# Optimization experiments

Measured on AMD Instinct MI355X. Metric: run time of the kernel, lower is better.

## Reference

```python
"""One inference step of a hybrid decoder trunk with parallel head groups (Hymba-style).

Each layer: adaLN(c)-modulated RMSNorm -> ONE combined input projection whose columns
are partitioned into [pool group u (POOL_WIDTH) | retention q | k | v | gate (RET_WIDTH each)].
Mixer A: causal multi-scale pooling over four channel groups (trailing windows 2,4,8,16,
cumulative-sum form, mean minus the token itself, per-group linear map, per-channel scale).
Mixer B: multi-scale retention (per-head decay gamma_h, rotary rotation of q/k,
chunkwise-recurrent form with per-token causal decay mask, per-head group norm, swish gate).
Both outputs are concatenated and sent through ONE output projection, gated residual add.
Then adaLN-modulated RMSNorm -> gated MLP whose gate branch passes a causal depthwise
conv (width 3) before SiLU -> gated residual add. Final RMSNorm.

Inputs:
  x_prompt (BATCH, SEQ, D_MODEL), x_sample (DEC_BATCH, DEC_SEQ, D_MODEL)
  c_prompt (BATCH, D_MODEL), c_sample (DEC_BATCH, D_MODEL)
  state_pool (DEPTH, DEC_BATCH, POOL_BUF, POOL_WIDTH)       last 15 pooling-input rows
  state_ret  (DEPTH, DEC_BATCH, RET_HEADS, RET_HEAD_DIM, RET_HEAD_DIM)  retention matrix state
  state_conv (DEPTH, DEC_BATCH, CONV_W-1, D_FF)             last 2 up-projected gate rows
  weights (leading DEPTH axis except g_final)
Output tuple:
  (y_prompt (BATCH, SEQ, D_MODEL),
   y_sample (DEC_BATCH, DEC_SEQ, D_MODEL),
   new_pool_prompt (DEPTH, BATCH, POOL_BUF, POOL_WIDTH),
   new_ret_prompt  (DEPTH, BATCH, RET_HEADS, RET_HEAD_DIM, RET_HEAD_DIM),
   new_conv_prompt (DEPTH, BATCH, CONV_W-1, D_FF),
   new_pool_sample (DEPTH, DEC_BATCH, POOL_BUF, POOL_WIDTH),
   new_ret_sample  (DEPTH, DEC_BATCH, RET_HEADS, RET_HEAD_DIM, RET_HEAD_DIM),
   new_conv_sample (DEPTH, DEC_BATCH, CONV_W-1, D_FF))
"""
import jax, jax.numpy as jnp
from jax import lax

D_MODEL = 1024
BATCH = 8
SEQ = 2048
DEPTH = 1
DEC_BATCH = 128
DEC_SEQ = 1
PAST_LEN = 16384

MIX_WIDTH = D_MODEL
POOL_WIDTH = MIX_WIDTH // 4
POOL_WINDOWS = (2, 4, 8, 16)
POOL_GROUPS = len(POOL_WINDOWS)
POOL_GROUP_DIM = POOL_WIDTH // POOL_GROUPS
POOL_BUF = max(POOL_WINDOWS) - 1
RET_WIDTH = MIX_WIDTH - POOL_WIDTH
RET_HEAD_DIM = 128
RET_HEADS = RET_WIDTH // RET_HEAD_DIM
RET_CHUNK = 128
ROPE_BASE = 10000.0
D_FF = ((8 * D_MODEL // 3 + 127) // 128) * 128
CONV_W = 3
N_MOD = 6
IN_COLS = POOL_WIDTH + 4 * RET_WIDTH
EPS = 1e-6
F32 = jnp.float32


def rmsnorm(x, g):
    xf = x.astype(F32)
    y = xf * lax.rsqrt(jnp.mean(xf * xf, axis=-1, keepdims=True) + EPS)
    return (y * g.astype(F32)).astype(x.dtype)


def rope(x, pos):
    half = x.shape[-1] // 2
    inv = ROPE_BASE ** (-jnp.arange(half, dtype=F32) / half)
    ang = pos.astype(F32)[:, None] * inv[None, :]
    cos, sin = jnp.cos(ang), jnp.sin(ang)
    x1, x2 = x[..., :half], x[..., half:]
    return jnp.concatenate([x1 * cos - x2 * sin, x1 * sin + x2 * cos], axis=-1)


def ret_log_gammas():
    return jnp.log(1.0 - jnp.exp2(-5.0 - jnp.arange(RET_HEADS, dtype=F32)))


def pool_mix(u_ext, pos0, w_pool, ls_pool):
    B = u_ext.shape[0]
    L = u_ext.shape[1] - POOL_BUF
    uf = u_ext.astype(F32)
    cs = jnp.concatenate([jnp.zeros_like(uf[:, :1]), jnp.cumsum(uf, axis=1)], axis=1)
    hi = POOL_BUF + 1 + jnp.arange(L)
    pos = pos0 + jnp.arange(L)
    u_new = uf[:, POOL_BUF:]
    outs = []
    for g, w in enumerate(POOL_WINDOWS):
        lo_c, hi_c = g * POOL_GROUP_DIM, (g + 1) * POOL_GROUP_DIM
        csg = cs[:, :, lo_c:hi_c]
        s = csg[:, hi] - csg[:, hi - w]
        cnt = jnp.minimum(w, pos + 1).astype(F32)
        outs.append(s / cnt[None, :, None] - u_new[:, :, lo_c:hi_c])
    p = jnp.stack(outs, axis=2)
    y = jnp.einsum('blgc,gcd->blgd', p, w_pool.astype(F32)).reshape(B, L, POOL_WIDTH)
    return y * ls_pool.astype(F32)


def retention(q, k, v, s0):
    B, H, L, d = q.shape
    C = RET_CHUNK if L % RET_CHUNK == 0 else L
    NC = L // C
    lg = ret_log_gammas()
    j = jnp.arange(C, dtype=F32)
    diff = j[:, None] - j[None, :]
    mask = jnp.where(diff >= 0, jnp.exp(lg[:, None, None] * jnp.maximum(diff, 0.0)), 0.0)
    q_dec = jnp.exp(lg[:, None] * (j + 1.0))[None, :, :, None]
    k_dec = jnp.exp(lg[:, None] * (C - 1.0 - j))[None, :, :, None]
    chunk_dec = jnp.exp(lg * C)[None, :, None, None]

    def step(s, qkv):
        qc, kc, vc = qkv
        att = jnp.einsum('bhid,bhjd->bhij', qc, kc) * mask
        o = (jnp.einsum('bhij,bhjd->bhid', att, vc)
             + jnp.einsum('bhik,bhkv->bhiv', qc, s) * q_dec)
        s_new = s * chunk_dec + jnp.einsum('bhjk,bhjv->bhkv', kc * k_dec, vc)
        return s_new, o

    split = lambda t: jnp.moveaxis(t.reshape(B, H, NC, C, d), 2, 0)
    s_fin, o = lax.scan(step, s0, (split(q), split(k), split(v)))
    o = jnp.moveaxis(o, 0, 2).reshape(B, H, L, d)
    return o, s_fin


def block(x, c, pool_prev, ret_prev, conv_prev, pos0,
          g_mix, g_ffn, w_ada, b_ada, w_in, w_pool, ls_pool, w_out,
          w_ffn_in, conv_w, conv_b, w_ffn_out):
    B, L, _ = x.shape
    mod = (jax.nn.silu(c.astype(F32)) @ w_ada + b_ada).reshape(B, N_MOD, 1, D_MODEL)
    sh_m, sc_m, gt_m, sh_f, sc_f, gt_f = (mod[:, i] for i in range(N_MOD))

    h = rmsnorm(x, g_mix) * (1.0 + sc_m) + sh_m
    z = h @ w_in
    P, R = POOL_WIDTH, RET_WIDTH
    u, q, k, v, gate = jnp.split(z, [P, P + R, P + 2 * R, P + 3 * R], axis=-1)

    u_ext = jnp.concatenate([pool_prev.astype(u.dtype), u], axis=1)
    pool_out = pool_mix(u_ext, pos0, w_pool, ls_pool)

    heads = lambda t: t.reshape(B, L, RET_HEADS, RET_HEAD_DIM).transpose(0, 2, 1, 3).astype(F32)
    pos = pos0 + jnp.arange(L)
    qh = rope(heads(q), pos)
    kh = rope(heads(k), pos) * (RET_HEAD_DIM ** -0.5)
    o, s_new = retention(qh, kh, heads(v), ret_prev.astype(F32))
    mu = jnp.mean(o, axis=-1, keepdims=True)
    var = jnp.mean(jnp.square(o - mu), axis=-1, keepdims=True)
    o = ((o - mu) * lax.rsqrt(var + EPS)).transpose(0, 2, 1, 3).reshape(B, L, RET_WIDTH)
    ret_out = jax.nn.silu(gate.astype(F32)) * o

    mix = jnp.concatenate([pool_out, ret_out], axis=-1) @ w_out
    x = x + gt_m * mix

    h = rmsnorm(x, g_ffn) * (1.0 + sc_f) + sh_f
    a, b = jnp.split(h @ w_ffn_in, [D_FF], axis=-1)
    a_ext = jnp.concatenate([conv_prev.astype(a.dtype), a], axis=1)
    acc = a_ext[:, 0:L] * conv_w[0]
    for i in range(1, CONV_W):
        acc = acc + a_ext[:, i:i + L] * conv_w[i]
    f = (jax.nn.silu(acc + conv_b) * b) @ w_ffn_out
    x = x + gt_f * f
    return x, u_ext[:, -POOL_BUF:], s_new, a_ext[:, -(CONV_W - 1):]


def setup_inputs(seed: int = 0) -> dict:
    key = jax.random.key(seed)
    ks = jax.random.split(key, 24)
    n = lambda k, s, scale: jax.random.normal(k, s, F32) * scale
    return {
        "x_prompt": n(ks[0], (BATCH, SEQ, D_MODEL), 1.0),
        "x_sample": n(ks[1], (DEC_BATCH, DEC_SEQ, D_MODEL), 1.0),
        "c_prompt": n(ks[2], (BATCH, D_MODEL), 1.0),
        "c_sample": n(ks[3], (DEC_BATCH, D_MODEL), 1.0),
        "state_pool": n(ks[4], (DEPTH, DEC_BATCH, POOL_BUF, POOL_WIDTH), 1.0),
        "state_ret": n(ks[5], (DEPTH, DEC_BATCH, RET_HEADS, RET_HEAD_DIM, RET_HEAD_DIM), 0.5),
        "state_conv": n(ks[6], (DEPTH, DEC_BATCH, CONV_W - 1, D_FF), 1.0),
        "g_mix": 1.0 + n(ks[7], (DEPTH, D_MODEL), 0.05),
        "g_ffn": 1.0 + n(ks[8], (DEPTH, D_MODEL), 0.05),
        "w_ada": n(ks[9], (DEPTH, D_MODEL, N_MOD * D_MODEL), 0.5 * D_MODEL ** -0.5),
        "b_ada": n(ks[10], (DEPTH, N_MOD * D_MODEL), 0.01),
        "w_in": n(ks[11], (DEPTH, D_MODEL, IN_COLS), D_MODEL ** -0.5),
        "w_pool": n(ks[12], (DEPTH, POOL_GROUPS, POOL_GROUP_DIM, POOL_GROUP_DIM), POOL_GROUP_DIM ** -0.5),
        "ls_pool": 1.0 + n(ks[13], (DEPTH, POOL_WIDTH), 0.1),
        "w_out": n(ks[14], (DEPTH, MIX_WIDTH, D_MODEL), MIX_WIDTH ** -0.5),
        "w_ffn_in": n(ks[15], (DEPTH, D_MODEL, 2 * D_FF), D_MODEL ** -0.5),
        "conv_w": n(ks[16], (DEPTH, CONV_W, D_FF), CONV_W ** -0.5),
        "conv_b": n(ks[17], (DEPTH, D_FF), 0.01),
        "w_ffn_out": n(ks[18], (DEPTH, D_FF, D_MODEL), D_FF ** -0.5),
        "g_final": 1.0 + n(ks[19], (D_MODEL,), 0.05),
    }


def reference(x_prompt, x_sample, c_prompt, c_sample, state_pool, state_ret, state_conv,
              g_mix, g_ffn, w_ada, b_ada, w_in, w_pool, ls_pool, w_out,
              w_ffn_in, conv_w, conv_b, w_ffn_out, g_final):
    yp, ys = x_prompt, x_sample
    bp = x_prompt.shape[0]
    pp_pool, pp_ret, pp_conv, sp_pool, sp_ret, sp_conv = [], [], [], [], [], []
    for l in range(DEPTH):
        params = (g_mix[l], g_ffn[l], w_ada[l], b_ada[l], w_in[l], w_pool[l], ls_pool[l],
                  w_out[l], w_ffn_in[l], conv_w[l], conv_b[l], w_ffn_out[l])
        yp, a1, a2, a3 = block(yp, c_prompt,
                               jnp.zeros((bp, POOL_BUF, POOL_WIDTH), x_prompt.dtype),
                               jnp.zeros((bp, RET_HEADS, RET_HEAD_DIM, RET_HEAD_DIM), F32),
                               jnp.zeros((bp, CONV_W - 1, D_FF), x_prompt.dtype),
                               0, *params)
        ys, b1, b2, b3 = block(ys, c_sample, state_pool[l], state_ret[l], state_conv[l],
                               PAST_LEN, *params)
        pp_pool.append(a1); pp_ret.append(a2); pp_conv.append(a3)
        sp_pool.append(b1); sp_ret.append(b2); sp_conv.append(b3)
    yp = rmsnorm(yp, g_final)
    ys = rmsnorm(ys, g_final)
    return (yp, ys, jnp.stack(pp_pool), jnp.stack(pp_ret), jnp.stack(pp_conv),
            jnp.stack(sp_pool), jnp.stack(sp_ret), jnp.stack(sp_conv))
```

## Files before the change

### kernel.hip

```cpp
#include <hip/hip_runtime.h>
#include <hip/hip_cooperative_groups.h>
#include <cstdio>
#include <cstdint>
namespace cg = cooperative_groups;

#ifndef MK_MULTI_LAUNCH
#define MK_MULTI_LAUNCH 0
#endif
#ifndef MK_XCD_BARRIER
#define MK_XCD_BARRIER 1
#endif

namespace pg8 {
#define PG8_LAS __attribute__((address_space(3)))
typedef unsigned short bf16_t;
typedef short bf16x8 __attribute__((ext_vector_type(8)));
typedef float f32x4 __attribute__((ext_vector_type(4)));
typedef unsigned u32x4 __attribute__((ext_vector_type(4)));
constexpr int BM = 256, BK = 64, HALF = 128, HTB = HALF * BK * 2  , STAGE_BYTES = 8 * HTB, NXCD = 8, WGM = 8;

__host__ __device__ __forceinline__ int lds_byte(int r, int c) { const int st = (r >> 4) * 2 + (c >> 5), rr = r & 15, cc = c & 31, ob = rr * 64 + cc * 2; return st * 1024 + (ob ^ (((ob >> 9) & 1) << 5)); }
__host__ __device__ __forceinline__ void stage_rc(int b, int& R, int& C) { const int st = b / 1024, sb = b % 1024, swz = sb ^ (((sb >> 9) & 1) << 5); R = (st >> 1) * 16 + swz / 64; C = (st & 1) * 32 + (swz % 64) / 2; }
__host__ __device__ __forceinline__ int perm32(int rho) { const int n = rho >> 4, i = rho & 15; return 8 * (i >> 2) + 4 * n + (i & 3); }

struct Unit { int pm, pn; };
struct Gemm { const bf16_t* A; const bf16_t* Bt; int M, N, K; };

struct StaticOrder {
    int nM, nN, nwg, G, c;
    __host__ __device__ void init(int M, int N, int G_, int c_) { nM = M / BM; nN = N / BM; nwg = nM * nN; G = G_; c = c_; }
    __host__ __device__ bool next(int i, Unit& u) const {
        const long L = (long)i * G + c; if (L >= nwg) return false;
        int wgid = (int)L; { const int q = nwg / NXCD, r = nwg % NXCD, xcd = wgid % NXCD, off = wgid / NXCD; wgid = (xcd < r ? xcd * (q + 1) : r * (q + 1) + (xcd - r) * q) + off; }
        const int nig = WGM * nN, gid = wgid / nig, fm = gid * WGM, gsz = (nM - fm) < WGM ? (nM - fm) : WGM;
        u.pm = fm + ((wgid % nig) % gsz); u.pn = (wgid % nig) / gsz; return true;
    }
    __device__ __forceinline__ void a_ready(const Unit&) const {}
    __device__ __forceinline__ void done(const Unit&) const {}
};

__device__ __forceinline__ unsigned cvt_pk_bf16(float lo, float hi) { unsigned r; asm volatile("v_cvt_pk_bf16_f32 %0, %1, %2" : "=v"(r) : "v"(lo), "v"(hi)); return r; }
template <class Epi, class Sched, bool ALIGN_EPI = false, bool SP2 = false>
__device__ __forceinline__ void gemm_phase(PG8_LAS unsigned char* lds, const Gemm g, const Sched& S, const Epi& E) {
    const int tid = threadIdx.x, wid = __builtin_amdgcn_readfirstlane(tid >> 6), lane = tid & 63, wr = wid >> 2, wc = wid & 3, fr = lane & 15, fq = lane >> 4;
    const int K = g.K, nt = K / BK;
    unsigned voffA[2], voffB[2];
#pragma unroll
    for (int i = 0; i < 2; ++i) { int R, C; stage_rc(tid * 16 + i * 8192, R, C); const int Rb = Epi::PERM ? ((R & ~31) + perm32(R & 31)) : R;
        voffA[i] = (unsigned)(R * K + C) * 2u; voffB[i] = (unsigned)(Rb * K + C) * 2u; }
    const size_t kstep = (size_t)(BK * 2);
    const size_t hstep = (size_t)HALF * K * 2;
    const size_t tstep = 2 * hstep;
    const unsigned ldsw = (unsigned)wid * 1024u;
    const int aoff = lds_byte(wr * 64 + fr, fq * 8), boff = lds_byte(wc * 32 + fr, fq * 8);
#define PG8_SA(b, h) (((b) * 2 + (h)) * HTB)
#define PG8_SB(b, h) ((4 + (b) * 2 + (h)) * HTB)
#define PG8_STAGE(bufoff, gbase, voff) do { _Pragma("unroll") for (int _i = 0; _i < 2; ++_i) \
        __builtin_amdgcn_global_load_lds((const unsigned*)((const char*)(gbase) + (voff)[_i]), (PG8_LAS unsigned*)(lds + (bufoff) + ldsw + _i * 8192), 16, 0, 0); } while (0)
#define PG8_LDA(dst, b, h) do { _Pragma("unroll") for (int m = 0; m < 4; ++m) _Pragma("unroll") for (int k = 0; k < 2; ++k) dst[m][k] = *(const PG8_LAS bf16x8*)(lds + PG8_SA(b, h) + aoff + m * 2048 + k * 1024); } while (0)
#define PG8_LDB(dst, b, h) do { _Pragma("unroll") for (int n = 0; n < 2; ++n) _Pragma("unroll") for (int k = 0; k < 2; ++k) dst[n][k] = *(const PG8_LAS bf16x8*)(lds + PG8_SB(b, h) + boff + n * 2048 + k * 1024); } while (0)
#define PG8_MMA(ai, bj, At, Bt) do { __builtin_amdgcn_s_setprio(1); _Pragma("unroll") for (int m = 0; m < 4; ++m) _Pragma("unroll") for (int n = 0; n < 2; ++n) _Pragma("unroll") for (int k = 0; k < 2; ++k) \
        acc[ai][bj][m][n] = __builtin_amdgcn_mfma_f32_16x16x32_bf16(Bt[n][k], At[m][k], acc[ai][bj][m][n], 0, 0, 0); __builtin_amdgcn_s_setprio(0); } while (0)
#define PG8_WAIT_V(n) asm volatile("s_waitcnt vmcnt(" #n ")" ::: "memory")
#define PG8_WAIT_L(n) asm volatile("s_waitcnt lgkmcnt(" #n ")" ::: "memory")
#define PG8_BAR __builtin_amdgcn_s_barrier()
#define PG8_SCHED __builtin_amdgcn_sched_barrier(0)
    Unit cur, nxt; int ui = 0;
    if (!S.next(0, cur)) return;
    f32x4 acc[2][2][4][2];
#pragma unroll
    for (int a = 0; a < 2; ++a)
#pragma unroll
        for (int b = 0; b < 2; ++b)
#pragma unroll
            for (int m = 0; m < 4; ++m)
#pragma unroll
                for (int n = 0; n < 2; ++n) acc[a][b][m][n] = (f32x4){0.f, 0.f, 0.f, 0.f};
    bf16x8 At[4][2], B0[2][2], B1[2][2];
    const char* cA = (const char*)g.A + (size_t)cur.pm * tstep; const char* cB = (const char*)g.Bt + (size_t)cur.pn * tstep;
    S.a_ready(cur);
    if constexpr (SP2) {
        PG8_STAGE(PG8_SB(0, 0), cB, voffB); PG8_STAGE(PG8_SB(0, 1), cB + hstep, voffB); PG8_STAGE(PG8_SA(0, 0), cA, voffA); PG8_STAGE(PG8_SA(0, 1), cA + hstep, voffA);
        if (wr == 1) PG8_BAR;
        PG8_WAIT_V(2); PG8_BAR;
        PG8_STAGE(PG8_SB(1, 0), cB + kstep, voffB); PG8_STAGE(PG8_SA(1, 0), cA + kstep, voffA); PG8_STAGE(PG8_SB(1, 1), cB + hstep + kstep, voffB);
        PG8_WAIT_V(6); PG8_BAR;
    } else {
        PG8_STAGE(PG8_SB(0, 0), cB, voffB); PG8_STAGE(PG8_SA(0, 0), cA, voffA); PG8_STAGE(PG8_SB(0, 1), cB + hstep, voffB); PG8_STAGE(PG8_SA(0, 1), cA + hstep, voffA);
        if (wr == 1) PG8_BAR;
        PG8_WAIT_V(4); PG8_BAR;
        PG8_STAGE(PG8_SB(1, 0), cB + kstep, voffB); PG8_STAGE(PG8_SA(1, 0), cA + kstep, voffA); PG8_STAGE(PG8_SB(1, 1), cB + hstep + kstep, voffB);
        PG8_WAIT_V(6); PG8_BAR;
    }
    for (;;) {
        const bool has_next = S.next(ui + 1, nxt);
        const char* nA = has_next ? (const char*)g.A + (size_t)nxt.pm * tstep : cA; const char* nB = has_next ? (const char*)g.Bt + (size_t)nxt.pn * tstep : cB;
        for (int t = 0; t < nt; t += 2) {
            const bool last = (t == nt - 2);
            const char* a1 = cA + (size_t)(t + 1) * kstep;
            const char* a2 = last ? nA : cA + (size_t)(t + 2) * kstep; const char* b2 = last ? nB : cB + (size_t)(t + 2) * kstep;
            const char* a3 = a2 + kstep; const char* b3 = b2 + kstep;
            if (last && has_next) S.a_ready(nxt);
            if constexpr (SP2) {
            PG8_LDB(B0, 0, 0); PG8_LDB(B1, 0, 1); PG8_SCHED; PG8_LDA(At, 0, 0); PG8_STAGE(PG8_SA(1, 1), a1 + hstep, voffA);
            PG8_WAIT_V(8); PG8_WAIT_L(0); PG8_BAR; PG8_MMA(0, 0, At, B0); PG8_MMA(0, 1, At, B1); PG8_BAR; PG8_SCHED;
            PG8_LDA(At, 0, 1); PG8_STAGE(PG8_SB(0, 0), b2, voffB); PG8_STAGE(PG8_SB(0, 1), b2 + hstep, voffB); PG8_STAGE(PG8_SA(0, 0), a2, voffA);
            PG8_WAIT_V(8); PG8_WAIT_L(0); PG8_BAR; PG8_MMA(1, 0, At, B0); PG8_MMA(1, 1, At, B1); PG8_BAR; PG8_SCHED;
            PG8_LDB(B0, 1, 0); PG8_LDB(B1, 1, 1); PG8_SCHED; PG8_LDA(At, 1, 0); PG8_STAGE(PG8_SA(0, 1), a2 + hstep, voffA);
            PG8_WAIT_V(8); PG8_WAIT_L(0); PG8_BAR; PG8_MMA(0, 0, At, B0); PG8_MMA(0, 1, At, B1); PG8_BAR; PG8_SCHED;
            PG8_LDA(At, 1, 1); PG8_STAGE(PG8_SB(1, 0), b3, voffB); PG8_STAGE(PG8_SB(1, 1), b3 + hstep, voffB); PG8_STAGE(PG8_SA(1, 0), a3, voffA);
            PG8_WAIT_V(8); PG8_WAIT_L(0); PG8_BAR; PG8_MMA(1, 0, At, B0); PG8_MMA(1, 1, At, B1); PG8_BAR; PG8_SCHED;
            } else {
            PG8_LDB(B0, 0, 0); PG8_SCHED; PG8_LDA(At, 0, 0); PG8_STAGE(PG8_SA(1, 1), a1 + hstep, voffA);
            PG8_WAIT_L(8); PG8_BAR; PG8_WAIT_L(0); PG8_MMA(0, 0, At, B0); PG8_BAR; PG8_SCHED;
            PG8_LDB(B1, 0, 1); PG8_STAGE(PG8_SB(0, 0), b2, voffB);
            PG8_BAR; PG8_WAIT_L(0); PG8_MMA(0, 1, At, B1); PG8_BAR;
            PG8_LDA(At, 0, 1); PG8_STAGE(PG8_SA(0, 0), a2, voffA);
            PG8_BAR; PG8_WAIT_L(0); PG8_MMA(1, 0, At, B0); PG8_BAR; PG8_SCHED;
            PG8_STAGE(PG8_SB(0, 1), b2 + hstep, voffB);
            PG8_WAIT_V(6); PG8_BAR; PG8_MMA(1, 1, At, B1); PG8_BAR;
            PG8_LDB(B0, 1, 0); PG8_SCHED; PG8_LDA(At, 1, 0); PG8_STAGE(PG8_SA(0, 1), a2 + hstep, voffA);
            PG8_WAIT_L(8); PG8_BAR; PG8_WAIT_L(0); PG8_MMA(0, 0, At, B0); PG8_BAR; PG8_SCHED;
            PG8_LDB(B1, 1, 1); PG8_STAGE(PG8_SB(1, 0), b3, voffB);
            PG8_BAR; PG8_WAIT_L(0); PG8_MMA(0, 1, At, B1); PG8_BAR;
            PG8_LDA(At, 1, 1); PG8_STAGE(PG8_SA(1, 0), a3, voffA);
            PG8_BAR; PG8_WAIT_L(0); PG8_MMA(1, 0, At, B0); PG8_BAR; PG8_SCHED;
            PG8_STAGE(PG8_SB(1, 1), b3 + hstep, voffB);
            PG8_WAIT_V(6); PG8_BAR; PG8_MMA(1, 1, At, B1); PG8_BAR;
            }
        }
        if constexpr (ALIGN_EPI) { if (wr == 0) PG8_BAR; }
        if constexpr (!Epi::AFTER_DRAIN) { E(acc, cur, wr, wc, fr, fq); S.done(cur); }
        if (!has_next) break;
#pragma unroll
        for (int a = 0; a < 2; ++a)
#pragma unroll
            for (int b = 0; b < 2; ++b)
#pragma unroll
                for (int m = 0; m < 4; ++m)
#pragma unroll
                    for (int n = 0; n < 2; ++n) acc[a][b][m][n] = (f32x4){0.f, 0.f, 0.f, 0.f};
        cur = nxt; cA = nA; cB = nB; ++ui;
        if constexpr (ALIGN_EPI) { if (wr == 1) PG8_BAR; }
    }
    PG8_WAIT_V(0);
    if constexpr (!ALIGN_EPI) { if (wr == 0) PG8_BAR; }
    PG8_BAR;
    if constexpr (Epi::AFTER_DRAIN) { E.fused(acc, cur, wr, wc, fr, fq, lds, wid, lane); S.done(cur); }
#undef PG8_SA
#undef PG8_SB
#undef PG8_STAGE
#undef PG8_LDA
#undef PG8_LDB
#undef PG8_MMA
#undef PG8_WAIT_V
#undef PG8_WAIT_L
#undef PG8_BAR
#undef PG8_SCHED
}
}

#define LAS __attribute__((address_space(3)))
typedef unsigned short bf16_t;
typedef float f32x4 __attribute__((ext_vector_type(4)));
typedef short bf16x8 __attribute__((ext_vector_type(8)));
typedef unsigned u32x4 __attribute__((ext_vector_type(4)));
typedef unsigned u32x2 __attribute__((ext_vector_type(2)));

constexpr int D = 1024, BP = 8, SEQ = 2048, MP = BP * SEQ, BS = 128, MR = MP + BS, MPAD = 16640;
constexpr int PW = 256, RW = 768, NH = 6, HD = 128, INC = 3328, DFF = 2816, NFF = 5632, NMODC = 6 * D;
constexpr int NCH = SEQ / 128, NBH = BP * NH;
constexpr float EPS = 1e-6f;
constexpr size_t O_YP = 0, O_YS = 16777216, O_PP = 16908288, O_RP = 16939008, O_CP = 17725440, O_PS = 17770496, O_RS = 18262016, O_CS = 30844928, O_END = 31565824;
constexpr size_t MiB = 1u << 20;
constexpr size_t WS_CTL = 0, WS_MOD = 1 * MiB, WS_ROPE = 5 * MiB, WS_VS = 7 * MiB, WS_WIN = 8 * MiB, WS_WOUT = 15 * MiB, WS_WFI = 17 * MiB, WS_WFO = 28 * MiB,
                 WS_HALO = 34 * MiB, WS_RA = 40 * MiB, WS_RB = 73 * MiB, WS_U = 106 * MiB, WS_GATE = 115 * MiB, WS_Q = 140 * MiB, WS_K = 165 * MiB,
                 WS_KT = 190 * MiB, WS_VT = 214 * MiB, WS_G = 140 * MiB, WS_END = 238 * MiB;
constexpr size_t HALO_N = (size_t)65 * 2 * DFF;
constexpr int LDS_BYTES = 147456;
constexpr int LDS_X = 131072;
constexpr int NPHASE = 11;

__device__ __forceinline__ float bf2f(unsigned v) { return __uint_as_float(v << 16); }
__device__ __forceinline__ unsigned f2bf(float f) { unsigned u = __float_as_uint(f); return (u + 0x7fffu + ((u >> 16) & 1u)) >> 16; }
__device__ __forceinline__ unsigned pk2(float lo, float hi) { return pg8::cvt_pk_bf16(lo, hi); }
__device__ __forceinline__ float silu_f(float x) { return x / (1.f + __expf(-x)); }
__device__ __forceinline__ float wave_sum(float v) {
#pragma unroll
    for (int o = 1; o < 64; o <<= 1) v += __shfl_xor(v, o);
    return v;
}
__device__ __forceinline__ float lg2_gamma(int h) { return log2f(1.0f - exp2f(-5.0f - (float)h)); }
__device__ __forceinline__ f32x4 mfma16(bf16x8 a, bf16x8 b, f32x4 c) { return __builtin_amdgcn_mfma_f32_16x16x32_bf16(a, b, c, 0, 0, 0); }
#define BLOCK_SYNC() do { asm volatile("s_waitcnt vmcnt(0) lgkmcnt(0)" ::: "memory"); __builtin_amdgcn_s_barrier(); asm volatile("" ::: "memory"); } while (0)
#define LDS_SYNC() do { asm volatile("s_waitcnt lgkmcnt(0)" ::: "memory"); __builtin_amdgcn_s_barrier(); asm volatile("" ::: "memory"); } while (0)

template <int MAP> __device__ __forceinline__ int wrow_map(int c) {
    if (MAP == 1) return (c & ~127) | (32 * ((c & 63) >> 4) + 16 * ((c & 127) >> 6) + (c & 15));
    if (MAP == 2) { const int a = c < DFF ? c : c - DFF; return 256 * (a >> 7) + (c < DFF ? 0 : 128) + (a & 127); }
    return c;
}
template <int MAP> __device__ __forceinline__ void p0_transpose_item(const float* __restrict__ W, int K, int N, bf16_t* __restrict__ WT, LAS float* scr, int item, int lane) {
    const int nblk = N / 32, kb = item / nblk, nb = item % nblk, k0 = 64 * kb, n0 = 32 * nb;
#pragma unroll 8
    for (int i = 0; i < 32; ++i) { const int kk = 2 * i + (lane >> 5); scr[kk * 33 + (lane & 31)] = W[(size_t)(k0 + kk) * N + n0 + (lane & 31)]; }
    asm volatile("s_waitcnt lgkmcnt(0)" ::: "memory");
    const int c = lane & 7;
#pragma unroll
    for (int j = 0; j < 4; ++j) { const int n = (lane >> 3) + 8 * j; const LAS float* s = scr + (8 * c) * 33 + n;
        u32x4 o; o.x = pk2(s[0 * 33], s[1 * 33]); o.y = pk2(s[2 * 33], s[3 * 33]); o.z = pk2(s[4 * 33], s[5 * 33]); o.w = pk2(s[6 * 33], s[7 * 33]);
        *(u32x4*)(WT + (size_t)wrow_map<MAP>(n0 + n) * K + k0 + 8 * c) = o; }
    asm volatile("s_waitcnt lgkmcnt(0)" ::: "memory");
}

__device__ __forceinline__ void phase0(LAS unsigned char* lds, int G, const float* c_p, const float* c_s, const float* w_ada, const float* b_ada,
                                       const float* w_in, const float* w_out, const float* w_fi, const float* w_fo,
                                       float* mod, float* rope, bf16_t* WTin, bf16_t* WTout, bf16_t* WTfi, bf16_t* WTfo) {
    const int tid = threadIdx.x, lane = tid & 63, w = __builtin_amdgcn_readfirstlane(tid >> 6), fr = lane & 15, fq = lane >> 4;
    LAS float* red = (LAS float*)lds;
    for (int it = blockIdx.x; it < NMODC / 32; it += G) {
        const int n0 = it * 32;
        f32x4 acc[9][2];
#pragma unroll
        for (int mt = 0; mt < 9; ++mt) { acc[mt][0] = (f32x4){0.f, 0.f, 0.f, 0.f}; acc[mt][1] = (f32x4){0.f, 0.f, 0.f, 0.f}; }
#pragma unroll 1
        for (int ks = 0; ks < 4; ++ks) {
            const int k0 = 128 * w + 32 * ks + fq * 8;
            bf16x8 bfr[2];
#pragma unroll
            for (int nt = 0; nt < 2; ++nt) {
                const float* wp = w_ada + (size_t)k0 * NMODC + n0 + 16 * nt + fr;
                float t[8];
#pragma unroll
                for (int j = 0; j < 8; ++j) t[j] = wp[(size_t)j * NMODC];
                u32x4 pk; pk.x = pk2(t[0], t[1]); pk.y = pk2(t[2], t[3]); pk.z = pk2(t[4], t[5]); pk.w = pk2(t[6], t[7]);
                bfr[nt] = __builtin_bit_cast(bf16x8, pk);
            }
#pragma unroll
            for (int mt = 0; mt < 9; ++mt) {
                const int row = 16 * mt + fr;
                u32x4 pk = (u32x4){0u, 0u, 0u, 0u};
                if (row < BP + BS) {
                    const float* cp = (row < BP ? c_p + (size_t)row * D : c_s + (size_t)(row - BP) * D) + k0;
                    const f32x4 a0 = *(const f32x4*)cp, a1 = *(const f32x4*)(cp + 4);
                    pk.x = pk2(silu_f(a0[0]), silu_f(a0[1])); pk.y = pk2(silu_f(a0[2]), silu_f(a0[3]));
                    pk.z = pk2(silu_f(a1[0]), silu_f(a1[1])); pk.w = pk2(silu_f(a1[2]), silu_f(a1[3]));
                }
                const bf16x8 afr = __builtin_bit_cast(bf16x8, pk);
                acc[mt][0] = mfma16(afr, bfr[0], acc[mt][0]);
                acc[mt][1] = mfma16(afr, bfr[1], acc[mt][1]);
            }
        }
#pragma unroll 1
        for (int r = 0; r < 8; ++r) {
            if (w == r) {
#pragma unroll
                for (int mt = 0; mt < 9; ++mt)
#pragma unroll
                    for (int nt = 0; nt < 2; ++nt)
#pragma unroll
                        for (int j = 0; j < 4; ++j) { const int idx = (16 * mt + 4 * fq + j) * 32 + 16 * nt + fr; red[idx] = (r == 0 ? 0.f : red[idx]) + acc[mt][nt][j]; }
            }
            LDS_SYNC();
        }
        for (int idx = tid; idx < (BP + BS) * 32; idx += 512) { const int row = idx >> 5, c = idx & 31; mod[(size_t)row * NMODC + n0 + c] = red[idx] + b_ada[n0 + c]; }
        LDS_SYNC();
    }
    {
        LAS float* scr = (LAS float*)(lds + w * 16384);
        const int gw = blockIdx.x * 8 + w, NGW = G * 8;
        constexpr int I_IN = (D / 64) * (INC / 32), I_OUT = (D / 64) * (D / 32), I_FI = (D / 64) * (NFF / 32), I_FO = (DFF / 64) * (D / 32);
        constexpr int NITEMS = I_IN + I_OUT + I_FI + I_FO;
        for (int it = NITEMS - 1 - gw; it >= 0; it -= NGW) {
            int r = it;
            if (r < I_IN) { p0_transpose_item<1>(w_in, D, INC, WTin, scr, r, lane); continue; } r -= I_IN;
            if (r < I_OUT) { p0_transpose_item<0>(w_out, D, D, WTout, scr, r, lane); continue; } r -= I_OUT;
            if (r < I_FI) { p0_transpose_item<2>(w_fi, D, NFF, WTfi, scr, r, lane); continue; } r -= I_FI;
            p0_transpose_item<0>(w_fo, DFF, D, WTfo, scr, r, lane);
        }
    }
    for (int idx = blockIdx.x * 512 + tid; idx < (SEQ + 1) * 64; idx += G * 512) {
        const int ps = idx >> 6, i = idx & 63;
        const double pos = ps == SEQ ? 16384.0 : (double)ps;
        const double inv = exp(-(double)i * (9.210340371976184 / 64.0));
        double s, c; sincos(pos * inv, &s, &c);
        rope[(size_t)ps * 128 + i] = (float)c; rope[(size_t)ps * 128 + 64 + i] = (float)s;
    }
}

template <int MODE> __device__ __forceinline__ void norm_phase(int G, const float* xp, const float* xs, const float* gvec, const float* mod, int sh_i, int sc_i, bf16_t* H, float* outy) {
    const int tid = threadIdx.x, lane = tid & 63, w = tid >> 6;
    const int gw = blockIdx.x * 8 + w, NGW = G * 8;
    const int nrows = MODE == 2 ? MR : MPAD;
    for (int r = gw; r < nrows; r += NGW) {
        if (MODE != 2 && r >= MR) {
            u32x2* o = (u32x2*)(H + (size_t)r * D) + lane;
#pragma unroll
            for (int j = 0; j < 4; ++j) o[64 * j] = (u32x2){0u, 0u};
            continue;
        }
        const float* src = MODE == 0 ? (r < MP ? xp + (size_t)r * D : xs + (size_t)(r - MP) * D) : outy + (size_t)r * D;
        const f32x4* xr = (const f32x4*)src + lane;
        f32x4 v[4]; float ss = 0.f;
#pragma unroll
        for (int j = 0; j < 4; ++j) { v[j] = xr[64 * j]; ss += (v[j][0] * v[j][0] + v[j][1] * v[j][1]) + (v[j][2] * v[j][2] + v[j][3] * v[j][3]); }
        const float rstd = rsqrtf(wave_sum(ss) * (1.f / D) + EPS);
        if (MODE == 2) {
            f32x4* o = (f32x4*)(outy + (size_t)r * D) + lane;
#pragma unroll
            for (int j = 0; j < 4; ++j) { const f32x4 g4 = ((const f32x4*)gvec)[lane + 64 * j]; o[64 * j] = v[j] * rstd * g4; }
        } else {
            const int nb = r < MP ? (r >> 11) : BP + (r - MP);
            const f32x4* scp = (const f32x4*)(mod + (size_t)nb * NMODC + sc_i * D) + lane;
            const f32x4* shp = (const f32x4*)(mod + (size_t)nb * NMODC + sh_i * D) + lane;
            u32x2* o = (u32x2*)(H + (size_t)r * D) + lane;
#pragma unroll
            for (int j = 0; j < 4; ++j) { const f32x4 g4 = ((const f32x4*)gvec)[lane + 64 * j], sc = scp[64 * j], sh = shp[64 * j];
                const f32x4 y = v[j] * rstd * g4 * (sc + 1.0f) + sh;
                o[64 * j] = (u32x2){pk2(y[0], y[1]), pk2(y[2], y[3])}; }
        }
    }
}

struct EpiIn {
    static constexpr bool PERM = false, AFTER_DRAIN = false;
    bf16_t *U, *Q, *Kb, *KT, *VT, *GATE; float* VS; const float* rope; float* out;
    __device__ __forceinline__ void operator()(const f32x4 (&acc)[2][2][4][2], const pg8::Unit& u, int wr, int wc, int fr, int fq) const {
        const int p0 = 16 * wc + 4 * fq;
#pragma unroll
        for (int bj = 0; bj < 2; ++bj) {
            const int blk = 2 * u.pn + bj;
            const int region = blk < 2 ? 0 : 1 + (blk - 2) / NH, h = blk < 2 ? blk : (blk - 2) % NH;
            const float lg = lg2_gamma(h);
#pragma unroll
            for (int ai = 0; ai < 2; ++ai)
#pragma unroll
                for (int m = 0; m < 4; ++m) {
                    const int r = u.pm * 256 + ai * 128 + wr * 64 + m * 16 + fr;
                    if (r >= MR) continue;
                    const bool samp = r >= MP; const int b = r >> 11, t = r & (SEQ - 1), bs = r - MP;
                    const f32x4 v0 = acc[ai][bj][m][0], v1 = acc[ai][bj][m][1];
                    if (region == 0) {
                        const int c0 = 128 * h + p0;
                        *(u32x2*)(U + (size_t)r * PW + c0) = (u32x2){pk2(v0[0], v0[1]), pk2(v0[2], v0[3])};
                        *(u32x2*)(U + (size_t)r * PW + c0 + 64) = (u32x2){pk2(v1[0], v1[1]), pk2(v1[2], v1[3])};
                        if (samp) { float* o = out + O_PS + ((size_t)bs * 15 + 14) * PW + c0; *(f32x4*)o = v0; *(f32x4*)(o + 64) = v1; }
                        else if (t >= SEQ - 15) { float* o = out + O_PP + ((size_t)b * 15 + (t - (SEQ - 15))) * PW + c0; *(f32x4*)o = v0; *(f32x4*)(o + 64) = v1; }
                    } else if (region == 1 || region == 2) {
                        const float* cs = rope + (size_t)(samp ? SEQ : t) * 128 + p0;
                        const f32x4 c4 = *(const f32x4*)cs, s4 = *(const f32x4*)(cs + 64);
                        f32x4 o1 = v0 * c4 - v1 * s4, o2 = v0 * s4 + v1 * c4;
                        if (region == 2) { o1 = o1 * 0.08838834764831845f; o2 = o2 * 0.08838834764831845f; }
                        bf16_t* dst = (region == 1 ? Q : Kb) + (size_t)r * RW + h * HD + p0;
                        *(u32x2*)dst = (u32x2){pk2(o1[0], o1[1]), pk2(o1[2], o1[3])};
                        *(u32x2*)(dst + 64) = (u32x2){pk2(o2[0], o2[1]), pk2(o2[2], o2[3])};
                        if (region == 2 && !samp) {
                            const float kd = exp2f((float)(127 - (t & 127)) * lg);
                            bf16_t* kt = KT + ((size_t)(b * NH + h) * HD + p0) * SEQ + t;
#pragma unroll
                            for (int e = 0; e < 4; ++e) { kt[(size_t)e * SEQ] = (bf16_t)f2bf(o1[e] * kd); kt[(size_t)(64 + e) * SEQ] = (bf16_t)f2bf(o2[e] * kd); }
                        }
                    } else if (region == 3) {
                        if (samp) { float* o = VS + (size_t)bs * RW + h * HD + p0; *(f32x4*)o = v0; *(f32x4*)(o + 64) = v1; }
                        else {
                            bf16_t* vt = VT + ((size_t)(b * NH + h) * HD + p0) * SEQ + t;
#pragma unroll
                            for (int e = 0; e < 4; ++e) { vt[(size_t)e * SEQ] = (bf16_t)f2bf(v0[e]); vt[(size_t)(64 + e) * SEQ] = (bf16_t)f2bf(v1[e]); }
                        }
                    } else {
                        bf16_t* dst = GATE + (size_t)r * RW + h * HD + p0;
                        *(u32x2*)dst = (u32x2){pk2(silu_f(v0[0]), silu_f(v0[1])), pk2(silu_f(v0[2]), silu_f(v0[3]))};
                        *(u32x2*)(dst + 64) = (u32x2){pk2(silu_f(v1[0]), silu_f(v1[1])), pk2(silu_f(v1[2]), silu_f(v1[3]))};
                    }
                }
        }
    }
};
struct EpiRes {
    static constexpr bool PERM = false, AFTER_DRAIN = false;
    const float *xp, *xs; const float* mod; int gate_i; float* outy; int from_out;
    __device__ __forceinline__ void operator()(const f32x4 (&acc)[2][2][4][2], const pg8::Unit& u, int wr, int wc, int fr, int fq) const {
#pragma unroll
        for (int ai = 0; ai < 2; ++ai)
#pragma unroll
            for (int m = 0; m < 4; ++m) {
                const int r = u.pm * 256 + ai * 128 + wr * 64 + m * 16 + fr;
                if (r >= MR) continue;
                const int nb = r < MP ? (r >> 11) : BP + (r - MP);
                const float* base = from_out ? outy + (size_t)r * D : (r < MP ? xp + (size_t)r * D : xs + (size_t)(r - MP) * D);
                const float* gp = mod + (size_t)nb * NMODC + gate_i * D;
#pragma unroll
                for (int bj = 0; bj < 2; ++bj)
#pragma unroll
                    for (int n = 0; n < 2; ++n) {
                        const int c = u.pn * 256 + bj * 128 + wc * 32 + n * 16 + fq * 4;
                        const f32x4 bv = *(const f32x4*)(base + c), gv = *(const f32x4*)(gp + c);
                        *(f32x4*)(outy + (size_t)r * D + c) = bv + gv * acc[ai][bj][m][n];
                    }
            }
    }
};
struct EpiFfn {
    static constexpr bool PERM = false, AFTER_DRAIN = false;
    bf16_t* Gb; float *AT, *AH, *BH; const float *cw, *cb, *sconv; float* out; LAS float* tail;
    __device__ __forceinline__ void operator()(const f32x4 (&acc)[2][2][4][2], const pg8::Unit& u, int wr, int wc, int fr, int fq) const {
        asm volatile("" : "+v"(fr), "+v"(fq));
        const int lane = fq * 16 + fr, pm = u.pm;
        int ca[2];
#pragma unroll
        for (int n = 0; n < 2; ++n) ca[n] = 128 * u.pn + 32 * wc + 16 * n + 4 * fq;
        if (pm == MP / 256) {
#pragma unroll
            for (int m = 0; m < 4; ++m)
#pragma unroll
                for (int n = 0; n < 2; ++n) {
                    const int bs = wr * 64 + m * 16 + fr;
                    const f32x4 a = acc[0][0][m][n], bb = acc[0][1][m][n];
                    const f32x4 s0 = *(const f32x4*)(sconv + ((size_t)bs * 2 + 0) * DFF + ca[n]), s1 = *(const f32x4*)(sconv + ((size_t)bs * 2 + 1) * DFF + ca[n]);
                    const f32x4 w0 = *(const f32x4*)(cw + ca[n]), w1 = *(const f32x4*)(cw + DFF + ca[n]), w2 = *(const f32x4*)(cw + 2 * DFF + ca[n]), cbv = *(const f32x4*)(cb + ca[n]);
                    const f32x4 cv = w0 * s0 + w1 * s1 + w2 * a + cbv;
                    f32x4 g;
#pragma unroll
                    for (int e = 0; e < 4; ++e) g[e] = silu_f(cv[e]) * bb[e];
                    *(u32x2*)(Gb + (size_t)(MP + bs) * DFF + ca[n]) = (u32x2){pk2(g[0], g[1]), pk2(g[2], g[3])};
                    *(f32x4*)(out + O_CS + ((size_t)bs * 2 + 0) * DFF + ca[n]) = s1;
                    *(f32x4*)(out + O_CS + ((size_t)bs * 2 + 1) * DFF + ca[n]) = a;
                }
            return;
        }
        if (fr >= 14) {
#pragma unroll
            for (int ai = 0; ai < 2; ++ai)
#pragma unroll
                for (int n = 0; n < 2; ++n) {
                    const f32x4 v = acc[ai][0][3][n];
                    *(LAS f32x4*)(tail + (((ai * 2 + wr) * 4 + wc) * 2 + (fr - 14)) * 32 + 16 * n + 4 * fq) = v;
                    if (ai == 1 && wr == 1) {
                        *(f32x4*)(AT + ((size_t)pm * 2 + (fr - 14)) * DFF + ca[n]) = v;
                        if ((pm & 7) == 7) *(f32x4*)(out + O_CP + ((size_t)(pm >> 3) * 2 + (fr - 14)) * DFF + ca[n]) = v;
                    }
                }
        }
        LDS_SYNC();
#pragma unroll
        for (int n = 0; n < 2; ++n) {
            const int can = 128 * u.pn + 32 * wc + 16 * n + 4 * fq;
            const f32x4 w0 = *(const f32x4*)(cw + can), w1 = *(const f32x4*)(cw + DFF + can), w2 = *(const f32x4*)(cw + 2 * DFF + can), cbv = *(const f32x4*)(cb + can);
#pragma unroll
            for (int ai = 0; ai < 2; ++ai) {
                const int s = ai * 2 + wr;
                f32x4 prev = (f32x4){0.f, 0.f, 0.f, 0.f};
                if (s > 0 && fr >= 14) prev = *(const LAS f32x4*)(tail + ((((s - 1) * 4) + wc) * 2 + (fr - 14)) * 32 + 16 * n + 4 * fq);
#pragma unroll
                for (int m = 0; m < 4; ++m) {
                    const int r = pm * 256 + ai * 128 + wr * 64 + m * 16 + fr;
                    const bool top = (s == 0 && m == 0 && fr < 2 && (pm & 7) != 0);
                    const f32x4 cur = acc[ai][0][m][n], bb = acc[ai][1][m][n];
                    f32x4 g;
#pragma unroll
                    for (int e = 0; e < 4; ++e) {
                        const float c1 = __shfl(cur[e], lane - 1), c2 = __shfl(cur[e], lane - 2), q1 = __shfl(prev[e], lane + 15), q2 = __shfl(prev[e], lane + 14);
                        const float a1 = fr >= 1 ? c1 : q1, a2 = fr >= 2 ? c2 : q2;
                        g[e] = silu_f(w0[e] * a2 + w1[e] * a1 + w2[e] * cur[e] + cbv[e]) * bb[e];
                    }
                    if (top) { *(f32x4*)(AH + ((size_t)pm * 2 + fr) * DFF + can) = cur; *(f32x4*)(BH + ((size_t)pm * 2 + fr) * DFF + can) = bb; }
                    else *(u32x2*)(Gb + (size_t)r * DFF + can) = (u32x2){pk2(g[0], g[1]), pk2(g[2], g[3])};
                    prev = cur;
                    asm volatile("" ::: "memory");
                }
            }
        }
    }
};

__device__ __forceinline__ void pool_matvec(LAS float* pbuf, int ntok, int row0, const float* w_pool, const float* ls_pool, bf16_t* MIX) {
    const int tid = threadIdx.x, d = tid & 63, g = (tid >> 6) & 3, half = tid >> 8;
    float wc[64];
#pragma unroll
    for (int c = 0; c < 64; ++c) wc[c] = w_pool[(size_t)(g * 64 + c) * 64 + d];
    const float ls = ls_pool[g * 64 + d];
    const int per = ntok >> 1;
    for (int tt = half * per; tt < (half + 1) * per; ++tt) {
        const LAS f32x4* pp = (const LAS f32x4*)(pbuf + tt * 256 + g * 64);
        float y = 0.f;
#pragma unroll
        for (int c4 = 0; c4 < 16; ++c4) { const f32x4 p4 = pp[c4]; y += p4[0] * wc[4 * c4] + p4[1] * wc[4 * c4 + 1] + p4[2] * wc[4 * c4 + 2] + p4[3] * wc[4 * c4 + 3]; }
        MIX[(size_t)(row0 + tt) * D + g * 64 + d] = (bf16_t)f2bf(y * ls);
    }
}

__device__ __forceinline__ void phase3(LAS unsigned char* lds, int G, const bf16_t* U, const bf16_t* Q, const bf16_t* Kb, const bf16_t* KT, const bf16_t* VT, const bf16_t* GATE,
                                       const float* VS, const float* state_pool, const float* state_ret, const float* w_pool, const float* ls_pool,
                                       bf16_t* SPREV, bf16_t* MIX, float* out) {
    const int tid = threadIdx.x, lane = tid & 63, w = __builtin_amdgcn_readfirstlane(tid >> 6), fr = lane & 15, fq = lane >> 4;
    constexpr int N_SCAN = NBH * 8, N_SRET = BS * NH, N_POOLP = MP / 32, N_POOLS = BS / 8;
    constexpr int NIT = N_SCAN + N_SRET + N_POOLP + N_POOLS;
    for (int it = blockIdx.x; it < NIT; it += G) {
        if (it < N_SCAN) {
            const int bh = it >> 3, dv0 = 32 * ((it >> 1) & 3), dk0 = 64 * (it & 1), h = bh % NH;
            int lf = lane; asm volatile("" : "+v"(lf));
            const int fr = lf & 15, fq = lf >> 4;
            const float gC = exp2f(128.f * lg2_gamma(h));
            LAS float* kv = (LAS float*)lds;
            const bf16_t* vt = VT + ((size_t)bh * HD + dv0 + fr) * SEQ + (2 * w) * 128 + fq * 8;
            const bf16_t* kt = KT + ((size_t)bh * HD + dk0 + fr) * SEQ + (2 * w) * 128 + fq * 8;
            bf16x8 Af[2][2][4];
#pragma unroll
            for (int ci = 0; ci < 2; ++ci)
#pragma unroll
                for (int mt = 0; mt < 2; ++mt)
#pragma unroll
                    for (int ks = 0; ks < 4; ++ks) Af[ci][mt][ks] = *(const bf16x8*)(vt + (size_t)(16 * mt) * SEQ + ci * 128 + ks * 32);
#pragma unroll
            for (int ci = 0; ci < 2; ++ci)
#pragma unroll
                for (int nt = 0; nt < 4; ++nt) {
                    bf16x8 Bf[4];
#pragma unroll
                    for (int ks = 0; ks < 4; ++ks) Bf[ks] = *(const bf16x8*)(kt + (size_t)(16 * nt) * SEQ + ci * 128 + ks * 32);
#pragma unroll
                    for (int mt = 0; mt < 2; ++mt) {
                        f32x4 a = (f32x4){0.f, 0.f, 0.f, 0.f};
#pragma unroll
                        for (int ks = 0; ks < 4; ++ks) a = mfma16(Bf[ks], Af[ci][mt][ks], a);
                        *(LAS f32x4*)(kv + ((2 * w + ci) * 32 + 16 * mt + fr) * 64 + 16 * nt + 4 * fq) = a;
                    }
                }
            LDS_SYNC();
            {
                const int dv = tid >> 4, dk4 = (tid & 15) * 4;
                f32x4 sv = (f32x4){0.f, 0.f, 0.f, 0.f};
                bf16_t* sp = SPREV + (((size_t)bh * NCH) * HD + dv0 + dv) * HD + dk0 + dk4;
#pragma unroll 4
                for (int c = 0; c < NCH; ++c) {
                    *(u32x2*)(sp + (size_t)c * HD * HD) = (u32x2){pk2(sv[0], sv[1]), pk2(sv[2], sv[3])};
                    const f32x4 k4 = *(const LAS f32x4*)(kv + (c * 32 + dv) * 64 + dk4);
                    sv = sv * gC + k4;
                }
                float* o = out + O_RP + ((size_t)bh * HD + dk0 + dk4) * HD + dv0 + dv;
#pragma unroll
                for (int e = 0; e < 4; ++e) o[(size_t)e * HD] = sv[e];
            }
            LDS_SYNC();
        } else if (it < N_SCAN + N_SRET) {
            const int id = it - N_SCAN, bs = id / NH, h = id % NH, row = MP + bs;
            const float gam = 1.0f - exp2f(-5.0f - (float)h);
            LAS float* red = (LAS float*)lds;
            LAS float* qv = red + 16 * 128;
            if (tid < 256) { const int i = tid & 127; qv[tid] = bf2f((tid < 128 ? Q : Kb)[(size_t)row * RW + h * HD + i]); }
            LDS_SYNC();
            const int dkg = tid >> 5, c4 = tid & 31;
            const f32x4 v4 = *(const f32x4*)(VS + (size_t)bs * RW + h * HD + 4 * c4);
            const float* s0 = state_ret + (((size_t)bs * NH + h) * HD + dkg * 8) * HD + 4 * c4;
            float* sn = out + O_RS + (((size_t)bs * NH + h) * HD + dkg * 8) * HD + 4 * c4;
            f32x4 part = (f32x4){0.f, 0.f, 0.f, 0.f};
#pragma unroll
            for (int i = 0; i < 8; ++i) {
                const f32x4 s = *(const f32x4*)(s0 + (size_t)i * HD);
                const float qd = qv[dkg * 8 + i], kd = qv[128 + dkg * 8 + i];
                part = part + s * qd;
                *(f32x4*)(sn + (size_t)i * HD) = s * gam + v4 * kd;
            }
            *(LAS f32x4*)(red + dkg * 128 + 4 * c4) = part;
            LDS_SYNC();
            if (w == 0) {
                float qk = 0.f;
#pragma unroll
                for (int i = 0; i < 2; ++i) qk += qv[lane + 64 * i] * qv[128 + lane + 64 * i];
                qk = wave_sum(qk);
                float o[2], s1 = 0.f;
#pragma unroll
                for (int i = 0; i < 2; ++i) { const int dv = lane + 64 * i; float a = 0.f;
#pragma unroll
                    for (int g = 0; g < 16; ++g) a += red[g * 128 + dv];
                    o[i] = qk * VS[(size_t)bs * RW + h * HD + dv] + gam * a; s1 += o[i]; }
                const float mu = wave_sum(s1) * (1.f / HD);
                float s2 = 0.f;
#pragma unroll
                for (int i = 0; i < 2; ++i) { o[i] -= mu; s2 += o[i] * o[i]; }
                const float rstd = rsqrtf(wave_sum(s2) * (1.f / HD) + EPS);
#pragma unroll
                for (int i = 0; i < 2; ++i) { const int dv = lane + 64 * i;
                    MIX[(size_t)row * D + PW + h * HD + dv] = (bf16_t)f2bf(o[i] * rstd * bf2f(GATE[(size_t)row * RW + h * HD + dv])); }
            }
            LDS_SYNC();
        } else if (it < N_SCAN + N_SRET + N_POOLP) {
            const int tile = it - N_SCAN - N_SRET, r0 = tile * 32, t0 = r0 & (SEQ - 1);
            LAS float* ub = (LAS float*)lds;
            LAS float* pb = ub + 47 * 256;
            for (int idx = tid; idx < 47 * 256; idx += 512) { const int rr = idx >> 8, ch = idx & 255, t = t0 - 15 + rr;
                ub[idx] = t >= 0 ? bf2f(U[(size_t)(r0 - 15 + rr) * PW + ch]) : 0.f; }
            LDS_SYNC();
            { const int ch = tid & 255, g = ch >> 6, wn = 2 << g;
#pragma unroll 1
              for (int i = 0; i < 16; ++i) { const int tt = (tid >> 8) * 16 + i; float s = 0.f;
                  for (int k = 0; k < wn; ++k) s += ub[(15 + tt - k) * 256 + ch];
                  const int cnt = min(wn, t0 + tt + 1);
                  pb[tt * 256 + ch] = s / (float)cnt - ub[(15 + tt) * 256 + ch]; } }
            LDS_SYNC();
            pool_matvec(pb, 32, r0, w_pool, ls_pool, MIX);
            LDS_SYNC();
        } else {
            const int s0i = (it - N_SCAN - N_SRET - N_POOLP) * 8;
            LAS float* pb = (LAS float*)lds;
            { const int ch = tid & 255, g = ch >> 6, wn = 2 << g;
#pragma unroll 1
              for (int i = 0; i < 4; ++i) { const int sidx = (tid >> 8) * 4 + i, bs = s0i + sidx;
                  const float un = bf2f(U[(size_t)(MP + bs) * PW + ch]); float s = un;
                  for (int j = 0; j < 15; ++j) { const float hv = state_pool[((size_t)bs * 15 + j) * PW + ch];
                      if (j >= 16 - wn) s += hv;
                      if (j >= 1) out[O_PS + ((size_t)bs * 15 + j - 1) * PW + ch] = hv; }
                  pb[sidx * 256 + ch] = s / (float)wn - un; } }
            LDS_SYNC();
            pool_matvec(pb, 8, MP + s0i, w_pool, ls_pool, MIX);
            LDS_SYNC();
        }
    }
}

__device__ __forceinline__ void sample_proj_item(LAS unsigned char* lds, int item, const bf16_t* A, const bf16_t* Bt, int K, const float* base, const float* mod, int gate_i, float* outy) {
    const int tid = threadIdx.x, w = __builtin_amdgcn_readfirstlane(tid >> 6), kh = w >> 2, rq = w & 3;
    int lf = tid & 63; asm volatile("" : "+v"(lf));
    const int fr = lf & 15, fq = lf >> 4;
    const int n0 = item * 16, Kh = K >> 1;
    const bf16_t* ap = A + (size_t)(MP + 32 * rq + fr) * K + kh * Kh + fq * 8;
    const bf16_t* bp = Bt + (size_t)(n0 + fr) * K + kh * Kh + fq * 8;
    f32x4 acc[2]; acc[0] = (f32x4){0.f, 0.f, 0.f, 0.f}; acc[1] = acc[0];
#pragma unroll 4
    for (int k = 0; k < Kh; k += 32) {
        const bf16x8 b = *(const bf16x8*)(bp + k), a0 = *(const bf16x8*)(ap + k), a1 = *(const bf16x8*)(ap + (size_t)16 * K + k);
        acc[0] = mfma16(b, a0, acc[0]); acc[1] = mfma16(b, a1, acc[1]);
    }
    LAS f32x4* xr = (LAS f32x4*)lds;
    if (kh == 1) { xr[(rq * 2 + 0) * 64 + lf] = acc[0]; xr[(rq * 2 + 1) * 64 + lf] = acc[1]; }
    LDS_SYNC();
    if (kh == 0) {
#pragma unroll
        for (int mt = 0; mt < 2; ++mt) {
            const f32x4 v = acc[mt] + xr[(rq * 2 + mt) * 64 + lf];
            const int m = 32 * rq + 16 * mt + fr, c = n0 + 4 * fq;
            const f32x4 bv = *(const f32x4*)(base + (size_t)m * D + c), gv = *(const f32x4*)(mod + (size_t)(BP + m) * NMODC + gate_i * D + c);
            *(f32x4*)(outy + (size_t)(MP + m) * D + c) = bv + gv * v;
        }
    }
    LDS_SYNC();
}

constexpr int RT_STRIDE = 272, RT_TILE = 128 * RT_STRIDE;
__device__ __forceinline__ bf16x8 rt_frag(const LAS unsigned char* tile, int row, int kel) { return *(const LAS bf16x8*)(tile + row * RT_STRIDE + kel * 2); }
__device__ __forceinline__ void phase4(LAS unsigned char* lds, int G, const bf16_t* Q, const bf16_t* Kb, const bf16_t* VT, const bf16_t* SPREV, const bf16_t* GATE, bf16_t* MIX,
                                       const bf16_t* WTout, const float* x_s, const float* mod, float* outy) {
    const int tid = threadIdx.x, lane = tid & 63, w = __builtin_amdgcn_readfirstlane(tid >> 6), wr = w >> 2, wc = w & 3, fr = lane & 15, fq = lane >> 4;
    LAS unsigned char* Tq = lds; LAS unsigned char* Tk = lds + RT_TILE; LAS unsigned char* Tv = lds + 2 * RT_TILE; LAS unsigned char* Ts = lds + 3 * RT_TILE;
    LAS float* red1 = (LAS float*)(lds + 4 * RT_TILE); LAS float* red2 = red1 + 512;
    for (int it = blockIdx.x; it < NBH * NCH + D / 16; it += G) {
        if (it >= NBH * NCH) { sample_proj_item(lds, it - NBH * NCH, MIX, WTout, D, x_s, mod, 2, outy); continue; }
        const int bh = it / NCH, c = it % NCH, b = bh / NH, h = bh % NH;
        int lf = lane; asm volatile("" : "+v"(lf));
        const int fr = lf & 15, fq = lf >> 4;
        const float lg = lg2_gamma(h);
        const size_t row0 = (size_t)b * SEQ + c * 128;
#pragma unroll
        for (int i = 0; i < 4; ++i) {
            const int idx = tid + 512 * i, row = idx >> 4, ch = idx & 15;
            const u32x4 vq = *(const u32x4*)(Q + (row0 + row) * RW + h * HD + ch * 8);
            const u32x4 vk = *(const u32x4*)(Kb + (row0 + row) * RW + h * HD + ch * 8);
            const u32x4 vv = *(const u32x4*)(VT + ((size_t)bh * HD + row) * SEQ + c * 128 + ch * 8);
            const u32x4 vs = *(const u32x4*)(SPREV + (((size_t)bh * NCH + c) * HD + row) * HD + ch * 8);
            *(LAS u32x4*)(Tq + row * RT_STRIDE + ch * 16) = vq; *(LAS u32x4*)(Tk + row * RT_STRIDE + ch * 16) = vk;
            *(LAS u32x4*)(Tv + row * RT_STRIDE + ch * 16) = vv; *(LAS u32x4*)(Ts + row * RT_STRIDE + ch * 16) = vs;
        }
        BLOCK_SYNC();
        f32x4 sa[4][2], o[4][2];
#pragma unroll
        for (int mt = 0; mt < 4; ++mt)
#pragma unroll
            for (int nt = 0; nt < 2; ++nt) { sa[mt][nt] = (f32x4){0.f, 0.f, 0.f, 0.f}; o[mt][nt] = sa[mt][nt]; }
#pragma unroll 1
        for (int ks = 0; ks < 4; ++ks) {
            bf16x8 a[4], bk[2], bs[2];
#pragma unroll
            for (int mt = 0; mt < 4; ++mt) a[mt] = rt_frag(Tq, 64 * wr + 16 * mt + fr, ks * 32 + fq * 8);
#pragma unroll
            for (int nt = 0; nt < 2; ++nt) { bk[nt] = rt_frag(Tk, 32 * wc + 16 * nt + fr, ks * 32 + fq * 8); bs[nt] = rt_frag(Ts, 32 * wc + 16 * nt + fr, ks * 32 + fq * 8); }
#pragma unroll
            for (int mt = 0; mt < 4; ++mt)
#pragma unroll
                for (int nt = 0; nt < 2; ++nt) { sa[mt][nt] = mfma16(a[mt], bk[nt], sa[mt][nt]); o[mt][nt] = mfma16(a[mt], bs[nt], o[mt][nt]); }
        }
        LDS_SYNC();
#pragma unroll
        for (int mt = 0; mt < 4; ++mt)
#pragma unroll
            for (int j = 0; j < 4; ++j) {
                const int i = 64 * wr + 16 * mt + 4 * fq + j;
                const float qd = exp2f((float)(i + 1) * lg);
#pragma unroll
                for (int nt = 0; nt < 2; ++nt) {
                    const int jj = 32 * wc + 16 * nt + fr, dl = i - jj;
                    const float mv = dl >= 0 ? sa[mt][nt][j] * exp2f((float)dl * lg) : 0.f;
                    *(LAS bf16_t*)(Tk + i * RT_STRIDE + jj * 2) = (bf16_t)f2bf(mv);
                    o[mt][nt][j] *= qd;
                }
                asm volatile("" ::: "memory");
            }
        LDS_SYNC();
#pragma unroll 1
        for (int ks = 0; ks < 4; ++ks) {
            if (32 * ks > 64 * wr + 63) continue;
            bf16x8 a[4], bv[2];
#pragma unroll
            for (int mt = 0; mt < 4; ++mt) a[mt] = rt_frag(Tk, 64 * wr + 16 * mt + fr, ks * 32 + fq * 8);
#pragma unroll
            for (int nt = 0; nt < 2; ++nt) bv[nt] = rt_frag(Tv, 32 * wc + 16 * nt + fr, ks * 32 + fq * 8);
#pragma unroll
            for (int mt = 0; mt < 4; ++mt)
#pragma unroll
                for (int nt = 0; nt < 2; ++nt) o[mt][nt] = mfma16(a[mt], bv[nt], o[mt][nt]);
        }
#pragma unroll
        for (int mt = 0; mt < 4; ++mt)
#pragma unroll
            for (int j = 0; j < 4; ++j) {
                float s = o[mt][0][j] + o[mt][1][j];
                s += __shfl_xor(s, 1); s += __shfl_xor(s, 2); s += __shfl_xor(s, 4); s += __shfl_xor(s, 8);
                if (fr == 0) red1[(64 * wr + 16 * mt + 4 * fq + j) * 4 + wc] = s;
            }
        LDS_SYNC();
#pragma unroll
        for (int mt = 0; mt < 4; ++mt)
#pragma unroll
            for (int j = 0; j < 4; ++j) {
                const int i = 64 * wr + 16 * mt + 4 * fq + j;
                const f32x4 rs = *(const LAS f32x4*)(red1 + i * 4);
                const float mu = ((rs[0] + rs[1]) + (rs[2] + rs[3])) * (1.f / HD);
                o[mt][0][j] -= mu; o[mt][1][j] -= mu;
                float s = o[mt][0][j] * o[mt][0][j] + o[mt][1][j] * o[mt][1][j];
                s += __shfl_xor(s, 1); s += __shfl_xor(s, 2); s += __shfl_xor(s, 4); s += __shfl_xor(s, 8);
                if (fr == 0) red2[i * 4 + wc] = s;
            }
        LDS_SYNC();
#pragma unroll
        for (int mt = 0; mt < 4; ++mt)
#pragma unroll
            for (int j = 0; j < 4; ++j) {
                const int i = 64 * wr + 16 * mt + 4 * fq + j;
                const f32x4 rs = *(const LAS f32x4*)(red2 + i * 4);
                const float rstd = rsqrtf(((rs[0] + rs[1]) + (rs[2] + rs[3])) * (1.f / HD) + EPS);
#pragma unroll
                for (int nt = 0; nt < 2; ++nt) {
                    const int dv = 32 * wc + 16 * nt + fr;
                    const float gt = bf2f(GATE[(row0 + i) * RW + h * HD + dv]);
                    MIX[(row0 + i) * D + PW + h * HD + dv] = (bf16_t)f2bf(o[mt][nt][j] * rstd * gt);
                }
                asm volatile("" ::: "memory");
            }
        BLOCK_SYNC();
    }
}

__device__ __forceinline__ void phase_fix(LAS unsigned char* lds, int G, const float* AT, const float* AH, const float* BH, const float* cw, const float* cb, bf16_t* Gb,
                                          const bf16_t* WTfo, const float* mod, float* outy) {
    for (int it = G - 1 - (int)blockIdx.x; it < D / 16; it += G) sample_proj_item(lds, it, Gb, WTfo, DFF, outy + (size_t)MP * D, mod, 5, outy);
    const int total = 64 * 2 * DFF;
    for (int idx = blockIdx.x * 512 + threadIdx.x; idx < total; idx += G * 512) {
        const int pm = idx / (2 * DFF), rem = idx % (2 * DFF), rr = rem / DFF, c = rem % DFF;
        if ((pm & 7) == 0) continue;
        const float a_m1 = rr == 0 ? AT[((size_t)(pm - 1) * 2 + 1) * DFF + c] : AH[((size_t)pm * 2 + 0) * DFF + c];
        const float a_m2 = rr == 0 ? AT[((size_t)(pm - 1) * 2 + 0) * DFF + c] : AT[((size_t)(pm - 1) * 2 + 1) * DFF + c];
        const float a0 = AH[((size_t)pm * 2 + rr) * DFF + c], bb = BH[((size_t)pm * 2 + rr) * DFF + c];
        const float cv = cw[c] * a_m2 + cw[DFF + c] * a_m1 + cw[2 * DFF + c] * a0 + cb[c];
        Gb[((size_t)pm * 256 + rr) * DFF + c] = (bf16_t)f2bf(silu_f(cv) * bb);
    }
}

#define XB_TMO      128
#define XB_XCNT(j)  (256  + 64 * (j))
#define XB_XSUB(j)  (1280 + 64 * (j))
#define XB_XGEN(j)  (2304 + 64 * (j))
#define XB_TOP      3328
#define XB_TOPGEN   3392
#define XCD_BAR_WORDS 3456
#define XB_SPIN_CAP (1u << 18)

__device__ __forceinline__ unsigned xb_ld(unsigned* p)              { return __hip_atomic_load(p, __ATOMIC_RELAXED, __HIP_MEMORY_SCOPE_AGENT); }
__device__ __forceinline__ unsigned xb_add(unsigned* p, unsigned v) { return __hip_atomic_fetch_add(p, v, __ATOMIC_RELAXED, __HIP_MEMORY_SCOPE_AGENT); }
__device__ __forceinline__ unsigned xb_xcc_id() { return (unsigned)__builtin_amdgcn_s_getreg((3 << 11) | 20) & 0xFu; }
#define XB_SPIN(cond, bar) do { unsigned _sp = 0; while (cond) { __builtin_amdgcn_s_sleep(1); \
    if ((++_sp & 255u) == 0u) { if (xb_ld(&(bar)[XB_TMO])) break; if (_sp > XB_SPIN_CAP) { atomicAdd(&(bar)[XB_TMO], 1u); break; } } } } while (0)

struct XcdBarrier {
    unsigned* bar; unsigned x;
    volatile LAS unsigned* st;
};

__device__ __forceinline__ XcdBarrier xcd_barrier_post(unsigned* bar, volatile LAS unsigned* st) {
    XcdBarrier b; b.bar = bar; b.x = xb_xcc_id(); b.st = st;
    if (threadIdx.x == 0) (void)xb_add(&bar[XB_XCNT(b.x)], 1u);
    return b;
}
__device__ __forceinline__ void xcd_barrier_complete(unsigned* bar, unsigned x, unsigned& nloc, unsigned& nx) {
    const unsigned G = gridDim.x * gridDim.y * gridDim.z;
    unsigned sum, cnt, mine, sp = 0u;
    for (;;) {
        sum = 0u; cnt = 0u; mine = 0u;
#pragma unroll
        for (unsigned j = 0; j < 16; ++j) { const unsigned c = xb_ld(&bar[XB_XCNT(j)]); sum += c; cnt += (c > 0u) ? 1u : 0u; mine = (j == x) ? c : mine; }
        if (sum == G) break;
        __builtin_amdgcn_s_sleep(1);
        if ((++sp & 255u) == 0u) { if (xb_ld(&bar[XB_TMO])) break; if (sp > XB_SPIN_CAP) { atomicAdd(&bar[XB_TMO], 1u); break; } }
    }
    nloc = mine > 0u ? mine : 1u; nx = cnt > 0u ? cnt : 1u;
}

__device__ __forceinline__ void xcd_barrier(const XcdBarrier& b) {
    asm volatile("s_waitcnt vmcnt(0)" ::: "memory");
    __syncthreads();
    if (threadIdx.x == 0) {
        unsigned* bar = b.bar;
        __builtin_amdgcn_s_waitcnt(0);
        unsigned nloc = b.st[0], nx = b.st[1];
        if (nloc == 0u) { xcd_barrier_complete(bar, b.x, nloc, nx); b.st[0] = nloc; b.st[1] = nx; }
        const unsigned old = xb_add(&bar[XB_XSUB(b.x)], 1u);
        const unsigned gen = old / nloc;
        if (old + 1u == (gen + 1u) * nloc) {
            __builtin_amdgcn_fence(__ATOMIC_RELEASE, "agent");
            asm volatile("s_waitcnt vmcnt(0)" ::: "memory");
            const unsigned og = xb_add(&bar[XB_TOP], 1u);
            const unsigned tg = og / nx;
            if (og + 1u == (tg + 1u) * nx) xb_add(&bar[XB_TOPGEN], 1u);
            else XB_SPIN(xb_ld(&bar[XB_TOPGEN]) == tg, bar);
            __builtin_amdgcn_fence(__ATOMIC_ACQUIRE, "agent");
            xb_add(&bar[XB_XGEN(b.x)], 1u);
            asm volatile("s_waitcnt vmcnt(0)" ::: "memory");
        } else {
            XB_SPIN(xb_ld(&bar[XB_XGEN(b.x)]) == gen, bar);
            __builtin_amdgcn_fence(__ATOMIC_ACQUIRE, "agent");
            asm volatile("s_waitcnt vmcnt(0)" ::: "memory");
        }
    }
    __syncthreads();
}


struct Args { const float* in[20]; float* out; unsigned char* ws; int ph_lo, ph_hi; };
__global__ void __launch_bounds__(512, 2) hymba_fwd(Args args) {
    extern __shared__ __attribute__((aligned(16))) unsigned char lds_raw[];
    LAS unsigned char* lds = (LAS unsigned char*)lds_raw;
    cg::grid_group grid = cg::this_grid();
    const int G = gridDim.x;
    unsigned char* ws = args.ws; float* out = args.out;
    const float *x_p = args.in[0], *x_s = args.in[1], *c_p = args.in[2], *c_s = args.in[3], *st_pool = args.in[4], *st_ret = args.in[5], *st_conv = args.in[6],
                *g_mix = args.in[7], *g_ffn = args.in[8], *w_ada = args.in[9], *b_ada = args.in[10], *w_in = args.in[11], *w_pool = args.in[12], *ls_pool = args.in[13],
                *w_out = args.in[14], *w_fi = args.in[15], *conv_w = args.in[16], *conv_b = args.in[17], *w_fo = args.in[18], *g_fin = args.in[19];
    float* mod = (float*)(ws + WS_MOD); float* rope = (float*)(ws + WS_ROPE); float* VS = (float*)(ws + WS_VS);
    bf16_t *WTin = (bf16_t*)(ws + WS_WIN), *WTout = (bf16_t*)(ws + WS_WOUT), *WTfi = (bf16_t*)(ws + WS_WFI), *WTfo = (bf16_t*)(ws + WS_WFO);
    float *AT = (float*)(ws + WS_HALO), *AH = AT + HALO_N, *BH = AH + HALO_N;
    bf16_t *RA = (bf16_t*)(ws + WS_RA), *RB = (bf16_t*)(ws + WS_RB), *Ub = (bf16_t*)(ws + WS_U), *GATE = (bf16_t*)(ws + WS_GATE), *Qb = (bf16_t*)(ws + WS_Q), *Kb = (bf16_t*)(ws + WS_K),
           *KT = (bf16_t*)(ws + WS_KT), *VT = (bf16_t*)(ws + WS_VT), *Gb = (bf16_t*)(ws + WS_G);
    bf16_t* SPREV = (bf16_t*)(out + O_YP);
    const int lo = args.ph_lo, hi = args.ph_hi;
#if MK_XCD_BARRIER && !MK_MULTI_LAUNCH
    volatile LAS unsigned* bst = (volatile LAS unsigned*)(lds + LDS_BYTES - 64);
    if (threadIdx.x < 4) bst[threadIdx.x] = 0u;
    __syncthreads();
    XcdBarrier xbar = xcd_barrier_post((unsigned*)(ws + WS_CTL), bst);
#endif
#ifndef PH_MASK
#define PH_MASK 0x7ff
#endif
#define IN(k) (((PH_MASK >> (k)) & 1) && lo <= (k) && (k) < hi)
#if MK_XCD_BARRIER && !MK_MULTI_LAUNCH
#define SEAM(k) do { if (IN(k) && IN((k) + 1)) { if (lo < 0) grid.sync(); else xcd_barrier(xbar); } } while (0)
#define SEAMX() xcd_barrier(xbar)
#else
#define SEAM(k) do { if (IN(k) && IN((k) + 1)) { grid.sync(); } } while (0)
#define SEAMX() grid.sync()
#endif

#ifndef PROBE_REP
#define PROBE_REP (-1)
#endif
#define PHASE(k, ...) do { if (IN(k)) { __VA_ARGS__; if (PROBE_REP == (k)) { SEAMX(); __VA_ARGS__; } } } while (0)
    PHASE(0, phase0(lds, G, c_p, c_s, w_ada, b_ada, w_in, w_out, w_fi, w_fo, mod, rope, WTin, WTout, WTfi, WTfo));
    SEAM(0);
    PHASE(1, norm_phase<0>(G, x_p, x_s, g_mix, mod, 0, 1, RA, nullptr));
    SEAM(1);
    PHASE(2, {
        pg8::Gemm g{RA, WTin, MPAD, INC, D}; pg8::StaticOrder S; S.init(MPAD, INC, G, (int)blockIdx.x);
        EpiIn E{Ub, Qb, Kb, KT, VT, GATE, VS, rope, out};
        pg8::gemm_phase<EpiIn, pg8::StaticOrder, true, true>(lds, g, S, E);
    });
    SEAM(2);
    PHASE(3, phase3(lds, G, Ub, Qb, Kb, KT, VT, GATE, VS, st_pool, st_ret, w_pool, ls_pool, SPREV, RB, out));
    SEAM(3);
    PHASE(4, phase4(lds, G, Qb, Kb, VT, SPREV, GATE, RB, WTout, x_s, mod, out + O_YP));
    SEAM(4);
    PHASE(5, {
        pg8::Gemm g{RB, WTout, MP, D, D}; pg8::StaticOrder S; S.init(MP, D, G, (int)blockIdx.x);
        EpiRes E{x_p, x_s, mod, 2, out + O_YP, 0};
        pg8::gemm_phase<EpiRes, pg8::StaticOrder, true, true>(lds, g, S, E);
    });
    SEAM(5);
    PHASE(6, norm_phase<1>(G, nullptr, nullptr, g_ffn, mod, 3, 4, RA, out + O_YP));
    SEAM(6);
    PHASE(7, {
        pg8::Gemm g{RA, WTfi, MPAD, NFF, D}; pg8::StaticOrder S; S.init(MPAD, NFF, G, (int)blockIdx.x);
        EpiFfn E{Gb, AT, AH, BH, conv_w, conv_b, st_conv, out, (LAS float*)(lds + LDS_X)};
        pg8::gemm_phase<EpiFfn, pg8::StaticOrder, true, true>(lds, g, S, E);
    });
    SEAM(7);
    PHASE(8, phase_fix(lds, G, AT, AH, BH, conv_w, conv_b, Gb, WTfo, mod, out + O_YP));
    SEAM(8);
    PHASE(9, {
        pg8::Gemm g{Gb, WTfo, MP, D, DFF}; pg8::StaticOrder S; S.init(MP, D, G, (int)blockIdx.x);
        EpiRes E{nullptr, nullptr, mod, 5, out + O_YP, 1};
        pg8::gemm_phase<EpiRes, pg8::StaticOrder, true, true>(lds, g, S, E);
    });
    SEAM(9);
    PHASE(10, norm_phase<2>(G, nullptr, nullptr, g_fin, nullptr, 0, 0, nullptr, out + O_YP));
#undef PHASE
#undef IN
#undef SEAM
#undef SEAMX
}

extern "C" void kernel_launch(void* const* d_in, const int* in_sizes, int n_in, void* d_out, int out_size, void* d_ws, size_t ws_size, hipStream_t stream) {
    static int grid = 0;
    if (grid == 0) {
        if (n_in != 20 || (size_t)out_size != O_END || ws_size < WS_END) { fprintf(stderr, "kernel_launch: unexpected problem shape (n_in %d, out %d, ws %zu)\n", n_in, out_size, ws_size); grid = -1; return; }
        int dev = 0, cus = 0, per_cu = 0;
        (void)hipGetDevice(&dev); (void)hipDeviceGetAttribute(&cus, hipDeviceAttributeMultiprocessorCount, dev);
        if (hipFuncSetAttribute((const void*)hymba_fwd, hipFuncAttributeMaxDynamicSharedMemorySize, LDS_BYTES) != hipSuccess) { fprintf(stderr, "kernel_launch: hipFuncSetAttribute failed\n"); grid = -1; return; }
        if (hipOccupancyMaxActiveBlocksPerMultiprocessor(&per_cu, (const void*)hymba_fwd, 512, LDS_BYTES) != hipSuccess || per_cu < 1) per_cu = 1;
        (void)hipGetLastError();
        grid = cus * per_cu;
        if (grid <= 0) grid = 256;
    }
    if (grid < 0) return;
    Args a{};
    for (int i = 0; i < 20; ++i) a.in[i] = (const float*)d_in[i];
    a.out = (float*)d_out; a.ws = (unsigned char*)d_ws;
#if MK_MULTI_LAUNCH
    for (int ph = 0; ph < NPHASE; ++ph) { a.ph_lo = ph; a.ph_hi = ph + 1; hipLaunchKernelGGL(hymba_fwd, dim3(grid), dim3(512), LDS_BYTES, stream, a); }
#else
    a.ph_lo = 0; a.ph_hi = NPHASE;
#if MK_XCD_BARRIER
    (void)hipMemsetAsync((char*)d_ws + WS_CTL, 0, 16384, stream);
#endif
    void* kargs[] = {&a};
    hipError_t e = hipLaunchCooperativeKernel((const void*)hymba_fwd, dim3(grid), dim3(512), kargs, LDS_BYTES, stream);
    if (e != hipSuccess) fprintf(stderr, "kernel_launch: cooperative launch failed: %s (grid %d)\n", hipGetErrorString(e), grid);
#endif
}
```

Measured before the change: 944.7 us.

## Restructure phase3 work split, sample projection tiling, and epilogue load batching

Several independent changes. The chunk-scan work in phase3 is split into finer items (16 per head instead of 8) with an XCD-aware block mapping, and phase3 now runs its sub-tasks as separate loops. The pooling tile load is vectorised. The sample projection uses 8-way K splitting with 64-row items and batched fragment loads. The EpiIn and EpiRes epilogues hoist rope and gate loads ahead of their compute. Together these aim to cut load latency and improve load balance, at the cost of more register pressure and LDS reduction traffic.

```diff
diff --git a/kernel.hip b/kernel.hip
--- a/kernel.hip
+++ b/kernel.hip
@@ -326,6 +326,7 @@
     static constexpr bool PERM = false, AFTER_DRAIN = false;
     bf16_t *U, *Q, *Kb, *KT, *VT, *GATE; float* VS; const float* rope; float* out;
     __device__ __forceinline__ void operator()(const f32x4 (&acc)[2][2][4][2], const pg8::Unit& u, int wr, int wc, int fr, int fq) const {
+        asm volatile("" : "+v"(fr), "+v"(fq));
         const int p0 = 16 * wc + 4 * fq;
 #pragma unroll
         for (int bj = 0; bj < 2; ++bj) {
@@ -333,7 +334,16 @@
             const int region = blk < 2 ? 0 : 1 + (blk - 2) / NH, h = blk < 2 ? blk : (blk - 2) % NH;
             const float lg = lg2_gamma(h);
 #pragma unroll
-            for (int ai = 0; ai < 2; ++ai)
+            for (int ai = 0; ai < 2; ++ai) {
+                f32x4 rc[4], rs[4];
+                if (region == 1 || region == 2) {
+#pragma unroll
+                    for (int m = 0; m < 4; ++m) {
+                        const int r = u.pm * 256 + ai * 128 + wr * 64 + m * 16 + fr;
+                        const float* cs = rope + (size_t)(r >= MP ? SEQ : (r & (SEQ - 1))) * 128 + p0;
+                        rc[m] = *(const f32x4*)cs; rs[m] = *(const f32x4*)(cs + 64);
+                    }
+                }
 #pragma unroll
                 for (int m = 0; m < 4; ++m) {
                     const int r = u.pm * 256 + ai * 128 + wr * 64 + m * 16 + fr;
@@ -347,8 +357,7 @@
                         if (samp) { float* o = out + O_PS + ((size_t)bs * 15 + 14) * PW + c0; *(f32x4*)o = v0; *(f32x4*)(o + 64) = v1; }
                         else if (t >= SEQ - 15) { float* o = out + O_PP + ((size_t)b * 15 + (t - (SEQ - 15))) * PW + c0; *(f32x4*)o = v0; *(f32x4*)(o + 64) = v1; }
                     } else if (region == 1 || region == 2) {
-                        const float* cs = rope + (size_t)(samp ? SEQ : t) * 128 + p0;
-                        const f32x4 c4 = *(const f32x4*)cs, s4 = *(const f32x4*)(cs + 64);
+                        const f32x4 c4 = rc[m], s4 = rs[m];
                         f32x4 o1 = v0 * c4 - v1 * s4, o2 = v0 * s4 + v1 * c4;
                         if (region == 2) { o1 = o1 * 0.08838834764831845f; o2 = o2 * 0.08838834764831845f; }
                         bf16_t* dst = (region == 1 ? Q : Kb) + (size_t)r * RW + h * HD + p0;
@@ -373,6 +382,7 @@
                         *(u32x2*)(dst + 64) = (u32x2){pk2(silu_f(v1[0]), silu_f(v1[1])), pk2(silu_f(v1[2]), silu_f(v1[3]))};
                     }
                 }
+            }
         }
     }
 };
@@ -380,23 +390,37 @@
     static constexpr bool PERM = false, AFTER_DRAIN = false;
     const float *xp, *xs; const float* mod; int gate_i; float* outy; int from_out;
     __device__ __forceinline__ void operator()(const f32x4 (&acc)[2][2][4][2], const pg8::Unit& u, int wr, int wc, int fr, int fq) const {
+        asm volatile("" : "+v"(fr), "+v"(fq));
+        const int c0 = u.pn * 256 + wc * 32 + fq * 4;
+        const int nb = u.pm >> 3;
+        const float* gp = mod + (size_t)nb * NMODC + gate_i * D + c0;
+        f32x4 gv[2][2];
+#pragma unroll
+        for (int bj = 0; bj < 2; ++bj)
+#pragma unroll
+            for (int n = 0; n < 2; ++n) gv[bj][n] = *(const f32x4*)(gp + bj * 128 + n * 16);
 #pragma unroll
         for (int ai = 0; ai < 2; ++ai)
 #pragma unroll
-            for (int m = 0; m < 4; ++m) {
-                const int r = u.pm * 256 + ai * 128 + wr * 64 + m * 16 + fr;
-                if (r >= MR) continue;
-                const int nb = r < MP ? (r >> 11) : BP + (r - MP);
-                const float* base = from_out ? outy + (size_t)r * D : (r < MP ? xp + (size_t)r * D : xs + (size_t)(r - MP) * D);
-                const float* gp = mod + (size_t)nb * NMODC + gate_i * D;
-#pragma unroll
-                for (int bj = 0; bj < 2; ++bj)
-#pragma unroll
-                    for (int n = 0; n < 2; ++n) {
-                        const int c = u.pn * 256 + bj * 128 + wc * 32 + n * 16 + fq * 4;
-                        const f32x4 bv = *(const f32x4*)(base + c), gv = *(const f32x4*)(gp + c);
-                        *(f32x4*)(outy + (size_t)r * D + c) = bv + gv * acc[ai][bj][m][n];
-                    }
+            for (int mh = 0; mh < 2; ++mh) {
+                f32x4 bv[2][2][2];
+#pragma unroll
+                for (int m2 = 0; m2 < 2; ++m2) {
+                    const size_t r = (size_t)(u.pm * 256 + ai * 128 + wr * 64 + (mh * 2 + m2) * 16 + fr);
+                    const float* base = (from_out ? outy : xp) + r * D + c0;
+#pragma unroll
+                    for (int bj = 0; bj < 2; ++bj)
+#pragma unroll
+                        for (int n = 0; n < 2; ++n) bv[m2][bj][n] = *(const f32x4*)(base + bj * 128 + n * 16);
+                }
+#pragma unroll
+                for (int m2 = 0; m2 < 2; ++m2) {
+                    const size_t r = (size_t)(u.pm * 256 + ai * 128 + wr * 64 + (mh * 2 + m2) * 16 + fr);
+#pragma unroll
+                    for (int bj = 0; bj < 2; ++bj)
+#pragma unroll
+                        for (int n = 0; n < 2; ++n) *(f32x4*)(outy + r * D + c0 + bj * 128 + n * 16) = bv[m2][bj][n] + gv[bj][n] * acc[ai][bj][mh * 2 + m2][n];
+                }
             }
     }
 };
@@ -473,175 +497,198 @@
     }
 };
 
-__device__ __forceinline__ void pool_matvec(LAS float* pbuf, int ntok, int row0, const float* w_pool, const float* ls_pool, bf16_t* MIX) {
-    const int tid = threadIdx.x, d = tid & 63, g = (tid >> 6) & 3, half = tid >> 8;
-    float wc[64];
-#pragma unroll
-    for (int c = 0; c < 64; ++c) wc[c] = w_pool[(size_t)(g * 64 + c) * 64 + d];
-    const float ls = ls_pool[g * 64 + d];
-    const int per = ntok >> 1;
-    for (int tt = half * per; tt < (half + 1) * per; ++tt) {
-        const LAS f32x4* pp = (const LAS f32x4*)(pbuf + tt * 256 + g * 64);
-        float y = 0.f;
-#pragma unroll
-        for (int c4 = 0; c4 < 16; ++c4) { const f32x4 p4 = pp[c4]; y += p4[0] * wc[4 * c4] + p4[1] * wc[4 * c4 + 1] + p4[2] * wc[4 * c4 + 2] + p4[3] * wc[4 * c4 + 3]; }
-        MIX[(size_t)(row0 + tt) * D + g * 64 + d] = (bf16_t)f2bf(y * ls);
-    }
-}
-
 __device__ __forceinline__ void phase3(LAS unsigned char* lds, int G, const bf16_t* U, const bf16_t* Q, const bf16_t* Kb, const bf16_t* KT, const bf16_t* VT, const bf16_t* GATE,
                                        const float* VS, const float* state_pool, const float* state_ret, const float* w_pool, const float* ls_pool,
-                                       bf16_t* SPREV, bf16_t* MIX, float* out) {
-    const int tid = threadIdx.x, lane = tid & 63, w = __builtin_amdgcn_readfirstlane(tid >> 6), fr = lane & 15, fq = lane >> 4;
-    constexpr int N_SCAN = NBH * 8, N_SRET = BS * NH, N_POOLP = MP / 32, N_POOLS = BS / 8;
-    constexpr int NIT = N_SCAN + N_SRET + N_POOLP + N_POOLS;
-    for (int it = blockIdx.x; it < NIT; it += G) {
-        if (it < N_SCAN) {
-            const int bh = it >> 3, dv0 = 32 * ((it >> 1) & 3), dk0 = 64 * (it & 1), h = bh % NH;
-            int lf = lane; asm volatile("" : "+v"(lf));
-            const int fr = lf & 15, fq = lf >> 4;
-            const float gC = exp2f(128.f * lg2_gamma(h));
-            LAS float* kv = (LAS float*)lds;
-            const bf16_t* vt = VT + ((size_t)bh * HD + dv0 + fr) * SEQ + (2 * w) * 128 + fq * 8;
-            const bf16_t* kt = KT + ((size_t)bh * HD + dk0 + fr) * SEQ + (2 * w) * 128 + fq * 8;
-            bf16x8 Af[2][2][4];
-#pragma unroll
-            for (int ci = 0; ci < 2; ++ci)
-#pragma unroll
-                for (int mt = 0; mt < 2; ++mt)
-#pragma unroll
-                    for (int ks = 0; ks < 4; ++ks) Af[ci][mt][ks] = *(const bf16x8*)(vt + (size_t)(16 * mt) * SEQ + ci * 128 + ks * 32);
-#pragma unroll
-            for (int ci = 0; ci < 2; ++ci)
-#pragma unroll
-                for (int nt = 0; nt < 4; ++nt) {
-                    bf16x8 Bf[4];
-#pragma unroll
-                    for (int ks = 0; ks < 4; ++ks) Bf[ks] = *(const bf16x8*)(kt + (size_t)(16 * nt) * SEQ + ci * 128 + ks * 32);
-#pragma unroll
-                    for (int mt = 0; mt < 2; ++mt) {
-                        f32x4 a = (f32x4){0.f, 0.f, 0.f, 0.f};
-#pragma unroll
-                        for (int ks = 0; ks < 4; ++ks) a = mfma16(Bf[ks], Af[ci][mt][ks], a);
-                        *(LAS f32x4*)(kv + ((2 * w + ci) * 32 + 16 * mt + fr) * 64 + 16 * nt + 4 * fq) = a;
-                    }
+                                       bf16_t* SPREV, bf16_t* MIX, float* out, int sel) {
+    const int tid = threadIdx.x, lane = tid & 63, w = __builtin_amdgcn_readfirstlane(tid >> 6);
+    const int vcu = (G % 8 == 0) ? ((int)blockIdx.x % 8) * (G / 8) + (int)blockIdx.x / 8 : (int)blockIdx.x;
+    if (sel == 0 || sel == 1)
+    for (int it = vcu; it < NBH * 16; it += G) {
+        const int bh = it >> 4, dv0 = 32 * ((it >> 2) & 3), dk0 = 32 * (it & 3), h = bh % NH;
+        int lf = lane; asm volatile("" : "+v"(lf));
+        const int fr = lf & 15, fq = lf >> 4;
+        const float gC = exp2f(128.f * lg2_gamma(h));
+        LAS float* kv = (LAS float*)lds;
+        const bf16_t* vt = VT + ((size_t)bh * HD + dv0 + fr) * SEQ + (2 * w) * 128 + fq * 8;
+        const bf16_t* kt = KT + ((size_t)bh * HD + dk0 + fr) * SEQ + (2 * w) * 128 + fq * 8;
+        bf16x8 Af[2][2][4], Bf[2][2][4];
+#pragma unroll
+        for (int ci = 0; ci < 2; ++ci)
+#pragma unroll
+            for (int mt = 0; mt < 2; ++mt)
+#pragma unroll
+                for (int ks = 0; ks < 4; ++ks) { Af[ci][mt][ks] = *(const bf16x8*)(vt + (size_t)(16 * mt) * SEQ + ci * 128 + ks * 32); Bf[ci][mt][ks] = *(const bf16x8*)(kt + (size_t)(16 * mt) * SEQ + ci * 128 + ks * 32); }
+#pragma unroll
+        for (int ci = 0; ci < 2; ++ci)
+#pragma unroll
+            for (int nt = 0; nt < 2; ++nt)
+#pragma unroll
+                for (int mt = 0; mt < 2; ++mt) {
+                    f32x4 a = (f32x4){0.f, 0.f, 0.f, 0.f};
+#pragma unroll
+                    for (int ks = 0; ks < 4; ++ks) a = mfma16(Bf[ci][nt][ks], Af[ci][mt][ks], a);
+                    *(LAS f32x4*)(kv + ((2 * w + ci) * 32 + 16 * mt + fr) * 36 + 16 * nt + 4 * fq) = a;
                 }
+        LDS_SYNC();
+        {
+            const int dv = tid >> 4, dk2 = (tid & 15) * 2;
+            float s0 = 0.f, s1 = 0.f;
+            bf16_t* sp = SPREV + (((size_t)bh * NCH) * HD + dv0 + dv) * HD + dk0 + dk2;
+#pragma unroll 4
+            for (int c = 0; c < NCH; ++c) {
+                *(unsigned*)(sp + (size_t)c * HD * HD) = pk2(s0, s1);
+                const LAS float* kp = kv + (c * 32 + dv) * 36 + dk2;
+                s0 = s0 * gC + kp[0]; s1 = s1 * gC + kp[1];
+            }
+            float* o = out + O_RP + ((size_t)bh * HD + dk0 + dk2) * HD + dv0 + dv;
+            o[0] = s0; o[HD] = s1;
+        }
+        LDS_SYNC();
+    }
+    if (sel == 0 || sel == 2)
+    for (int id = blockIdx.x; id < BS * NH; id += G) {
+        const int bs = id / NH, h = id % NH, row = MP + bs;
+        const float gam = 1.0f - exp2f(-5.0f - (float)h);
+        LAS float* red = (LAS float*)lds;
+        LAS float* qv = red + 16 * 128;
+        const int dkg = tid >> 5, c4 = tid & 31;
+        const float* s0p = state_ret + (((size_t)bs * NH + h) * HD + dkg * 8) * HD + 4 * c4;
+        f32x4 sv[8];
+#pragma unroll
+        for (int i = 0; i < 8; ++i) sv[i] = *(const f32x4*)(s0p + (size_t)i * HD);
+        const f32x4 v4 = *(const f32x4*)(VS + (size_t)bs * RW + h * HD + 4 * c4);
+        if (tid < 256) { const int i = tid & 127; qv[tid] = bf2f((tid < 128 ? Q : Kb)[(size_t)row * RW + h * HD + i]); }
+        float vsl[2] = {0.f, 0.f}, gtl[2] = {0.f, 0.f};
+        if (w == 0) {
+#pragma unroll
+            for (int i = 0; i < 2; ++i) { vsl[i] = VS[(size_t)bs * RW + h * HD + lane + 64 * i]; gtl[i] = bf2f(GATE[(size_t)row * RW + h * HD + lane + 64 * i]); }
+        }
+        LDS_SYNC();
+        float* sn = out + O_RS + (((size_t)bs * NH + h) * HD + dkg * 8) * HD + 4 * c4;
+        f32x4 part = (f32x4){0.f, 0.f, 0.f, 0.f};
+#pragma unroll
+        for (int i = 0; i < 8; ++i) {
+            const float qd = qv[dkg * 8 + i], kd = qv[128 + dkg * 8 + i];
+            part = part + sv[i] * qd;
+            *(f32x4*)(sn + (size_t)i * HD) = sv[i] * gam + v4 * kd;
+        }
+        *(LAS f32x4*)(red + dkg * 128 + 4 * c4) = part;
+        LDS_SYNC();
+        if (w == 0) {
+            float qk = 0.f;
+#pragma unroll
+            for (int i = 0; i < 2; ++i) qk += qv[lane + 64 * i] * qv[128 + lane + 64 * i];
+            qk = wave_sum(qk);
+            float o[2], s1 = 0.f;
+#pragma unroll
+            for (int i = 0; i < 2; ++i) { const int dv = lane + 64 * i; float a = 0.f;
+#pragma unroll
+                for (int g = 0; g < 16; ++g) a += red[g * 128 + dv];
+                o[i] = qk * vsl[i] + gam * a; s1 += o[i]; }
+            const float mu = wave_sum(s1) * (1.f / HD);
+            float s2 = 0.f;
+#pragma unroll
+            for (int i = 0; i < 2; ++i) { o[i] -= mu; s2 += o[i] * o[i]; }
+            const float rstd = rsqrtf(wave_sum(s2) * (1.f / HD) + EPS);
+#pragma unroll
+            for (int i = 0; i < 2; ++i) MIX[(size_t)row * D + PW + h * HD + lane + 64 * i] = (bf16_t)f2bf(o[i] * rstd * gtl[i]);
+        }
+        LDS_SYNC();
+    }
+    if (sel == 0 || sel == 3) {
+        const int d = tid & 63, g = (tid >> 6) & 3, half = tid >> 8;
+        float wc[64];
+#pragma unroll
+        for (int c = 0; c < 64; ++c) wc[c] = w_pool[(size_t)(g * 64 + c) * 64 + d];
+        const float ls = ls_pool[g * 64 + d];
+        LAS float* ub = (LAS float*)lds;
+        LAS float* pb = ub + 47 * 256;
+        for (int it = blockIdx.x; it < MP / 32 + BS / 8; it += G) {
+            int ntok, row0;
+            if (it < MP / 32) {
+                const int r0 = it * 32, t0 = r0 & (SEQ - 1);
+                ntok = 32; row0 = r0;
+                u32x4 raw[3];
+#pragma unroll
+                for (int i = 0; i < 3; ++i) { const int idx = tid + 512 * i, rr = idx >> 5, c8 = idx & 31; raw[i] = (u32x4){0u, 0u, 0u, 0u};
+                    if (idx < 47 * 32 && t0 - 15 + rr >= 0) raw[i] = *(const u32x4*)(U + (size_t)(r0 - 15 + rr) * PW + c8 * 8); }
+#pragma unroll
+                for (int i = 0; i < 3; ++i) { const int idx = tid + 512 * i, rr = idx >> 5, c8 = idx & 31;
+                    if (idx < 47 * 32) { LAS f32x4* dst = (LAS f32x4*)(ub + rr * 256 + c8 * 8);
+                        dst[0] = (f32x4){bf2f(raw[i].x & 0xffffu), bf2f(raw[i].x >> 16), bf2f(raw[i].y & 0xffffu), bf2f(raw[i].y >> 16)};
+                        dst[1] = (f32x4){bf2f(raw[i].z & 0xffffu), bf2f(raw[i].z >> 16), bf2f(raw[i].w & 0xffffu), bf2f(raw[i].w >> 16)}; } }
+                LDS_SYNC();
+                { const int ch = tid & 255, gg = ch >> 6, wn = 2 << gg;
+#pragma unroll 1
+                  for (int i = 0; i < 16; ++i) { const int tt = (tid >> 8) * 16 + i; float s = 0.f;
+                      for (int k = 0; k < wn; ++k) s += ub[(15 + tt - k) * 256 + ch];
+                      const int cnt = min(wn, t0 + tt + 1);
+                      pb[tt * 256 + ch] = s / (float)cnt - ub[(15 + tt) * 256 + ch]; } }
+            } else {
+                const int s0i = (it - MP / 32) * 8;
+                ntok = 8; row0 = MP + s0i;
+                const int sidx = tid >> 6, c4 = tid & 63, bs = s0i + sidx, wn = 2 << (c4 >> 4);
+                f32x4 hv[15];
+#pragma unroll
+                for (int j = 0; j < 15; ++j) hv[j] = *(const f32x4*)(state_pool + ((size_t)bs * 15 + j) * PW + 4 * c4);
+                const u32x2 ur = *(const u32x2*)(U + (size_t)(MP + bs) * PW + 4 * c4);
+                const f32x4 un = (f32x4){bf2f(ur.x & 0xffffu), bf2f(ur.x >> 16), bf2f(ur.y & 0xffffu), bf2f(ur.y >> 16)};
+                f32x4 sm = un;
+#pragma unroll
+                for (int j = 0; j < 15; ++j) { if (j >= 16 - wn) sm = sm + hv[j];
+                    if (j >= 1) *(f32x4*)(out + O_PS + ((size_t)bs * 15 + j - 1) * PW + 4 * c4) = hv[j]; }
+                *(LAS f32x4*)(pb + sidx * 256 + 4 * c4) = sm * (1.0f / (float)wn) - un;
+            }
             LDS_SYNC();
-            {
-                const int dv = tid >> 4, dk4 = (tid & 15) * 4;
-                f32x4 sv = (f32x4){0.f, 0.f, 0.f, 0.f};
-                bf16_t* sp = SPREV + (((size_t)bh * NCH) * HD + dv0 + dv) * HD + dk0 + dk4;
-#pragma unroll 4
-                for (int c = 0; c < NCH; ++c) {
-                    *(u32x2*)(sp + (size_t)c * HD * HD) = (u32x2){pk2(sv[0], sv[1]), pk2(sv[2], sv[3])};
-                    const f32x4 k4 = *(const LAS f32x4*)(kv + (c * 32 + dv) * 64 + dk4);
-                    sv = sv * gC + k4;
-                }
-                float* o = out + O_RP + ((size_t)bh * HD + dk0 + dk4) * HD + dv0 + dv;
-#pragma unroll
-                for (int e = 0; e < 4; ++e) o[(size_t)e * HD] = sv[e];
+            const int per = ntok >> 1;
+            for (int tt = half * per; tt < (half + 1) * per; ++tt) {
+                const LAS f32x4* pp = (const LAS f32x4*)(pb + tt * 256 + g * 64);
+                float y = 0.f;
+#pragma unroll
+                for (int c4 = 0; c4 < 16; ++c4) { const f32x4 p4 = pp[c4]; y += p4[0] * wc[4 * c4] + p4[1] * wc[4 * c4 + 1] + p4[2] * wc[4 * c4 + 2] + p4[3] * wc[4 * c4 + 3]; }
+                MIX[(size_t)(row0 + tt) * D + g * 64 + d] = (bf16_t)f2bf(y * ls);
             }
             LDS_SYNC();
-        } else if (it < N_SCAN + N_SRET) {
-            const int id = it - N_SCAN, bs = id / NH, h = id % NH, row = MP + bs;
-            const float gam = 1.0f - exp2f(-5.0f - (float)h);
-            LAS float* red = (LAS float*)lds;
-            LAS float* qv = red + 16 * 128;
-            if (tid < 256) { const int i = tid & 127; qv[tid] = bf2f((tid < 128 ? Q : Kb)[(size_t)row * RW + h * HD + i]); }
-            LDS_SYNC();
-            const int dkg = tid >> 5, c4 = tid & 31;
-            const f32x4 v4 = *(const f32x4*)(VS + (size_t)bs * RW + h * HD + 4 * c4);
-            const float* s0 = state_ret + (((size_t)bs * NH + h) * HD + dkg * 8) * HD + 4 * c4;
-            float* sn = out + O_RS + (((size_t)bs * NH + h) * HD + dkg * 8) * HD + 4 * c4;
-            f32x4 part = (f32x4){0.f, 0.f, 0.f, 0.f};
-#pragma unroll
-            for (int i = 0; i < 8; ++i) {
-                const f32x4 s = *(const f32x4*)(s0 + (size_t)i * HD);
-                const float qd = qv[dkg * 8 + i], kd = qv[128 + dkg * 8 + i];
-                part = part + s * qd;
-                *(f32x4*)(sn + (size_t)i * HD) = s * gam + v4 * kd;
-            }
-            *(LAS f32x4*)(red + dkg * 128 + 4 * c4) = part;
-            LDS_SYNC();
-            if (w == 0) {
-                float qk = 0.f;
-#pragma unroll
-                for (int i = 0; i < 2; ++i) qk += qv[lane + 64 * i] * qv[128 + lane + 64 * i];
-                qk = wave_sum(qk);
-                float o[2], s1 = 0.f;
-#pragma unroll
-                for (int i = 0; i < 2; ++i) { const int dv = lane + 64 * i; float a = 0.f;
-#pragma unroll
-                    for (int g = 0; g < 16; ++g) a += red[g * 128 + dv];
-                    o[i] = qk * VS[(size_t)bs * RW + h * HD + dv] + gam * a; s1 += o[i]; }
-                const float mu = wave_sum(s1) * (1.f / HD);
-                float s2 = 0.f;
-#pragma unroll
-                for (int i = 0; i < 2; ++i) { o[i] -= mu; s2 += o[i] * o[i]; }
-                const float rstd = rsqrtf(wave_sum(s2) * (1.f / HD) + EPS);
-#pragma unroll
-                for (int i = 0; i < 2; ++i) { const int dv = lane + 64 * i;
-                    MIX[(size_t)row * D + PW + h * HD + dv] = (bf16_t)f2bf(o[i] * rstd * bf2f(GATE[(size_t)row * RW + h * HD + dv])); }
-            }
-            LDS_SYNC();
-        } else if (it < N_SCAN + N_SRET + N_POOLP) {
-            const int tile = it - N_SCAN - N_SRET, r0 = tile * 32, t0 = r0 & (SEQ - 1);
-            LAS float* ub = (LAS float*)lds;
-            LAS float* pb = ub + 47 * 256;
-            for (int idx = tid; idx < 47 * 256; idx += 512) { const int rr = idx >> 8, ch = idx & 255, t = t0 - 15 + rr;
-                ub[idx] = t >= 0 ? bf2f(U[(size_t)(r0 - 15 + rr) * PW + ch]) : 0.f; }
-            LDS_SYNC();
-            { const int ch = tid & 255, g = ch >> 6, wn = 2 << g;
-#pragma unroll 1
-              for (int i = 0; i < 16; ++i) { const int tt = (tid >> 8) * 16 + i; float s = 0.f;
-                  for (int k = 0; k < wn; ++k) s += ub[(15 + tt - k) * 256 + ch];
-                  const int cnt = min(wn, t0 + tt + 1);
-                  pb[tt * 256 + ch] = s / (float)cnt - ub[(15 + tt) * 256 + ch]; } }
-            LDS_SYNC();
-            pool_matvec(pb, 32, r0, w_pool, ls_pool, MIX);
-            LDS_SYNC();
-        } else {
-            const int s0i = (it - N_SCAN - N_SRET - N_POOLP) * 8;
-            LAS float* pb = (LAS float*)lds;
-            { const int ch = tid & 255, g = ch >> 6, wn = 2 << g;
-#pragma unroll 1
-              for (int i = 0; i < 4; ++i) { const int sidx = (tid >> 8) * 4 + i, bs = s0i + sidx;
-                  const float un = bf2f(U[(size_t)(MP + bs) * PW + ch]); float s = un;
-                  for (int j = 0; j < 15; ++j) { const float hv = state_pool[((size_t)bs * 15 + j) * PW + ch];
-                      if (j >= 16 - wn) s += hv;
-                      if (j >= 1) out[O_PS + ((size_t)bs * 15 + j - 1) * PW + ch] = hv; }
-                  pb[sidx * 256 + ch] = s / (float)wn - un; } }
-            LDS_SYNC();
-            pool_matvec(pb, 8, MP + s0i, w_pool, ls_pool, MIX);
-            LDS_SYNC();
-        }
-    }
-}
-
-__device__ __forceinline__ void sample_proj_item(LAS unsigned char* lds, int item, const bf16_t* A, const bf16_t* Bt, int K, const float* base, const float* mod, int gate_i, float* outy) {
-    const int tid = threadIdx.x, w = __builtin_amdgcn_readfirstlane(tid >> 6), kh = w >> 2, rq = w & 3;
+        }
+    }
+}
+
+template <int K> __device__ __forceinline__ void sample_proj_item(LAS unsigned char* lds, int item, const bf16_t* A, const bf16_t* Bt, const float* base, const float* mod, int gate_i, float* outy) {
+    constexpr int KS = K / 8, NST = KS / 32, NB = 6;
+    const int tid = threadIdx.x, w = __builtin_amdgcn_readfirstlane(tid >> 6);
     int lf = tid & 63; asm volatile("" : "+v"(lf));
     const int fr = lf & 15, fq = lf >> 4;
-    const int n0 = item * 16, Kh = K >> 1;
-    const bf16_t* ap = A + (size_t)(MP + 32 * rq + fr) * K + kh * Kh + fq * 8;
-    const bf16_t* bp = Bt + (size_t)(n0 + fr) * K + kh * Kh + fq * 8;
-    f32x4 acc[2]; acc[0] = (f32x4){0.f, 0.f, 0.f, 0.f}; acc[1] = acc[0];
-#pragma unroll 4
-    for (int k = 0; k < Kh; k += 32) {
-        const bf16x8 b = *(const bf16x8*)(bp + k), a0 = *(const bf16x8*)(ap + k), a1 = *(const bf16x8*)(ap + (size_t)16 * K + k);
-        acc[0] = mfma16(b, a0, acc[0]); acc[1] = mfma16(b, a1, acc[1]);
+    const int n0 = (item >> 1) * 16, m0 = (item & 1) * 64;
+    const bf16_t* ap = A + (size_t)(MP + m0 + fr) * K + w * KS + fq * 8;
+    const bf16_t* bp = Bt + (size_t)(n0 + fr) * K + w * KS + fq * 8;
+    f32x4 acc[4];
+#pragma unroll
+    for (int mt = 0; mt < 4; ++mt) acc[mt] = (f32x4){0.f, 0.f, 0.f, 0.f};
+#pragma unroll
+    for (int s0 = 0; s0 < NST; s0 += NB) {
+        bf16x8 bfr[NB], afr[NB][4];
+#pragma unroll
+        for (int i = 0; i < NB; ++i) if (s0 + i < NST) { bfr[i] = *(const bf16x8*)(bp + (s0 + i) * 32);
+#pragma unroll
+            for (int mt = 0; mt < 4; ++mt) afr[i][mt] = *(const bf16x8*)(ap + (size_t)(16 * mt) * K + (s0 + i) * 32); }
+#pragma unroll
+        for (int i = 0; i < NB; ++i) if (s0 + i < NST) {
+#pragma unroll
+            for (int mt = 0; mt < 4; ++mt) acc[mt] = mfma16(bfr[i], afr[i][mt], acc[mt]);
+        }
     }
     LAS f32x4* xr = (LAS f32x4*)lds;
-    if (kh == 1) { xr[(rq * 2 + 0) * 64 + lf] = acc[0]; xr[(rq * 2 + 1) * 64 + lf] = acc[1]; }
+#pragma unroll
+    for (int mt = 0; mt < 4; ++mt) xr[(w * 4 + mt) * 64 + lf] = acc[mt];
     LDS_SYNC();
-    if (kh == 0) {
-#pragma unroll
-        for (int mt = 0; mt < 2; ++mt) {
-            const f32x4 v = acc[mt] + xr[(rq * 2 + mt) * 64 + lf];
-            const int m = 32 * rq + 16 * mt + fr, c = n0 + 4 * fq;
-            const f32x4 bv = *(const f32x4*)(base + (size_t)m * D + c), gv = *(const f32x4*)(mod + (size_t)(BP + m) * NMODC + gate_i * D + c);
-            *(f32x4*)(outy + (size_t)(MP + m) * D + c) = bv + gv * v;
-        }
+    if (tid < 256) {
+        const int mt = tid >> 6;
+        f32x4 v = xr[mt * 64 + lf];
+#pragma unroll
+        for (int ww = 1; ww < 8; ++ww) v = v + xr[(ww * 4 + mt) * 64 + lf];
+        const int m = m0 + 16 * mt + fr, c = n0 + 4 * fq;
+        const f32x4 bv = *(const f32x4*)(base + (size_t)m * D + c), gv = *(const f32x4*)(mod + (size_t)(BP + m) * NMODC + gate_i * D + c);
+        *(f32x4*)(outy + (size_t)(MP + m) * D + c) = bv + gv * v;
     }
     LDS_SYNC();
 }
@@ -653,8 +700,8 @@
     const int tid = threadIdx.x, lane = tid & 63, w = __builtin_amdgcn_readfirstlane(tid >> 6), wr = w >> 2, wc = w & 3, fr = lane & 15, fq = lane >> 4;
     LAS unsigned char* Tq = lds; LAS unsigned char* Tk = lds + RT_TILE; LAS unsigned char* Tv = lds + 2 * RT_TILE; LAS unsigned char* Ts = lds + 3 * RT_TILE;
     LAS float* red1 = (LAS float*)(lds + 4 * RT_TILE); LAS float* red2 = red1 + 512;
-    for (int it = blockIdx.x; it < NBH * NCH + D / 16; it += G) {
-        if (it >= NBH * NCH) { sample_proj_item(lds, it - NBH * NCH, MIX, WTout, D, x_s, mod, 2, outy); continue; }
+    for (int it = blockIdx.x; it < NBH * NCH + D / 8; it += G) {
+        if (it >= NBH * NCH) { sample_proj_item<D>(lds, it - NBH * NCH, MIX, WTout, x_s, mod, 2, outy); continue; }
         const int bh = it / NCH, c = it % NCH, b = bh / NH, h = bh % NH;
         int lf = lane; asm volatile("" : "+v"(lf));
         const int fr = lf & 15, fq = lf >> 4;
@@ -761,7 +808,7 @@
 
 __device__ __forceinline__ void phase_fix(LAS unsigned char* lds, int G, const float* AT, const float* AH, const float* BH, const float* cw, const float* cb, bf16_t* Gb,
                                           const bf16_t* WTfo, const float* mod, float* outy) {
-    for (int it = G - 1 - (int)blockIdx.x; it < D / 16; it += G) sample_proj_item(lds, it, Gb, WTfo, DFF, outy + (size_t)MP * D, mod, 5, outy);
+    for (int it = G - 1 - (int)blockIdx.x; it < D / 8; it += G) sample_proj_item<DFF>(lds, it, Gb, WTfo, outy + (size_t)MP * D, mod, 5, outy);
     const int total = 64 * 2 * DFF;
     for (int idx = blockIdx.x * 512 + threadIdx.x; idx < total; idx += G * 512) {
         const int pm = idx / (2 * DFF), rem = idx % (2 * DFF), rr = rem / DFF, c = rem % DFF;
@@ -892,7 +939,11 @@
         pg8::gemm_phase<EpiIn, pg8::StaticOrder, true, true>(lds, g, S, E);
     });
     SEAM(2);
-    PHASE(3, phase3(lds, G, Ub, Qb, Kb, KT, VT, GATE, VS, st_pool, st_ret, w_pool, ls_pool, SPREV, RB, out));
+    #ifndef PROBE_SUB
+#define PROBE_SUB 0
+#endif
+    if (IN(3)) { phase3(lds, G, Ub, Qb, Kb, KT, VT, GATE, VS, st_pool, st_ret, w_pool, ls_pool, SPREV, RB, out, 0);
+        if (PROBE_SUB) { SEAMX(); phase3(lds, G, Ub, Qb, Kb, KT, VT, GATE, VS, st_pool, st_ret, w_pool, ls_pool, SPREV, RB, out, PROBE_SUB); } }
     SEAM(3);
     PHASE(4, phase4(lds, G, Qb, Kb, VT, SPREV, GATE, RB, WTout, x_s, mod, out + O_YP));
     SEAM(4);
```

Result: faster. 876.8 us (-7.2%).
